# Optimization experiments

Hardware: AMD Instinct MI355X
Metric: run time of the kernel (lower is better)

The kernel has to match this reference:

```python
"""One layer of a hybrid bidirectional encoder trunk, applied to two request groups with shared weights.

Layer = [adaLN-modulated pre-RMSNorm -> parallel token mixers (differential attention with T5 relative bias + QK-norm,
bidirectional chunked GLA) from ONE combined input projection -> per-branch projection to D_MODEL -> per-channel
sigmoid-gated merge -> ONE output projection -> adaLN gate + residual] then
[adaLN-modulated pre-RMSNorm -> squared-ReLU MLP -> adaLN gate + residual].

Inputs:  x_prompt (BATCH, SEQ, D_MODEL), x_sample (DEC_BATCH, DEC_SEQ, D_MODEL),
         c_prompt (BATCH, D_MODEL), c_sample (DEC_BATCH, D_MODEL), weights (per-layer weights stacked on a DEPTH axis).
Outputs: (y_prompt (BATCH, SEQ, D_MODEL), y_sample (DEC_BATCH, DEC_SEQ, D_MODEL)).
"""
import math
import jax, jax.numpy as jnp
from jax import lax
import numpy as np

D_MODEL = 1024
BATCH = 1
SEQ = 16384
DEPTH = 1
DEC_BATCH = 16
DEC_SEQ = 2048

HEAD_DIM_A = 64
V_DIM_A = 2 * HEAD_DIM_A
N_HEADS_A = D_MODEL // V_DIM_A
D_A = N_HEADS_A * V_DIM_A
QK_A = N_HEADS_A * 2 * HEAD_DIM_A
Q_BLOCK = 128
N_HEADS_B = 4
DK_B = D_MODEL // 2
DV_B = D_MODEL
KEY_DIM_B = DK_B // N_HEADS_B
V_DIM_B = DV_B // N_HEADS_B
GATE_RANK = 16
GATE_NORM = 16.0
CHUNK = 64
N_BUCKETS = 32
MAX_DISTANCE = 128
D_FF = 4 * D_MODEL
EPS = 1e-6

IN_SPLIT = [QK_A, QK_A, D_A, DK_B, DK_B, DV_B, DV_B, GATE_RANK, GATE_RANK, D_MODEL, D_MODEL]
IN_OFFSETS = [int(v) for v in np.cumsum(IN_SPLIT)[:-1]]
D_IN = int(sum(IN_SPLIT))


def rms_norm(x, g):
    xf = x.astype(jnp.float32)
    y = xf * lax.rsqrt(jnp.mean(xf * xf, axis=-1, keepdims=True) + EPS)
    return (y * g.astype(jnp.float32)).astype(x.dtype)


def t5_bucket(rel):
    """Bidirectional T5 bucket of rel = key_pos - query_pos (int32)."""
    nb = N_BUCKETS // 2
    max_exact = nb // 2
    ret = (rel > 0).astype(jnp.int32) * nb
    n = jnp.abs(rel)
    nf = jnp.maximum(n, 1).astype(jnp.float32)
    large = max_exact + (jnp.log(nf / max_exact) / math.log(MAX_DISTANCE / max_exact)
                         * (nb - max_exact)).astype(jnp.int32)
    large = jnp.minimum(large, nb - 1)
    return ret + jnp.where(n < max_exact, n, large)


def diff_attention(q, k, v, lam, rel_bias):
    """q, k: (B,S,H,2,dh) QK-normed; v: (B,S,H,dv); returns (B,S,H,dv).
    Full bidirectional attention, swept over 128-query blocks."""
    B, S = q.shape[0], q.shape[1]
    nblk = S // Q_BLOCK
    scale = HEAD_DIM_A ** -0.5
    qb = q.reshape(B, nblk, Q_BLOCK, N_HEADS_A, 2, HEAD_DIM_A).transpose(1, 0, 2, 3, 4, 5)
    kpos = jnp.arange(S, dtype=jnp.int32)
    vf = v.astype(jnp.float32)

    def one_block(args):
        q_blk, i = args
        qpos = i * Q_BLOCK + jnp.arange(Q_BLOCK, dtype=jnp.int32)
        bias = rel_bias[t5_bucket(kpos[None, :] - qpos[:, None])]
        bias = bias.transpose(2, 0, 1).astype(jnp.float32)
        s = jnp.einsum('bqhmd,bkhmd->bmhqk', q_blk, k).astype(jnp.float32) * scale + bias
        p = jax.nn.softmax(s, axis=-1)
        w = p[:, 0] - lam * p[:, 1]
        return jnp.einsum('bhqk,bkhd->bqhd', w, vf)

    o = lax.map(one_block, (qb, jnp.arange(nblk, dtype=jnp.int32)))
    return o.transpose(1, 0, 2, 3, 4).reshape(B, S, N_HEADS_A, V_DIM_A)


def gla_scan(q, k, v, g):
    """One-direction chunked GLA. q,k,g: (B,S,H,dk) float32 (g = log decay <= 0); v: (B,S,H,dv).
    Recurrence S_t = diag(exp g_t) S_{t-1} + k_t v_t^T, o_t = q_t S_t."""
    B, S, H, dk = q.shape
    dv = v.shape[-1]
    nc = S // CHUNK

    def to_chunks(t):
        return t.reshape(B, nc, CHUNK, H, t.shape[-1]).transpose(1, 0, 3, 2, 4)

    mask = jnp.tril(jnp.ones((CHUNK, CHUNK), dtype=bool))[:, :, None]

    def step(state, inp):
        qc, kc, vc, gc = inp
        b = jnp.cumsum(gc, axis=2)
        o_inter = jnp.einsum('bhcd,bhde->bhce', qc * jnp.exp(b), state)
        diff = b[:, :, :, None, :] - b[:, :, None, :, :]
        decay = jnp.where(mask, jnp.exp(jnp.minimum(diff, 0.0)), 0.0)
        a = jnp.einsum('bhid,bhjd,bhijd->bhij', qc, kc, decay)
        o = o_inter + jnp.einsum('bhij,bhje->bhie', a, vc)
        b_last = b[:, :, -1:, :]
        state = (jnp.exp(b_last[:, :, 0, :, None]) * state
                 + jnp.einsum('bhjd,bhje->bhde', kc * jnp.exp(b_last - b), vc))
        return state, o

    s0 = jnp.zeros((B, H, dk, dv), jnp.float32)
    _, o = lax.scan(step, s0, (to_chunks(q), to_chunks(k), to_chunks(v), to_chunks(g)))
    return o.transpose(1, 0, 3, 2, 4).reshape(B, S, H, dv)


def bidirectional_gla(q, k, v, g_fwd, g_bwd):
    o_f = gla_scan(q, k, v, g_fwd)
    flip = lambda t: jnp.flip(t, axis=1)
    o_b = flip(gla_scan(flip(q), flip(k), flip(v), flip(g_bwd)))
    return o_f + o_b


def encoder_layer(x, c, layer_idx, rel_bias, w_ada, b_ada, norm1_g, w_in, q_norm_g, k_norm_g,
                  lam_q1, lam_k1, lam_q2, lam_k2, subln_g, w_gate_f, b_gate_f, w_gate_b, b_gate_b,
                  gla_norm_g, w_branch_a, w_branch_b, w_out, norm2_g, w_up, w_down):
    B, S, _ = x.shape
    mod = jax.nn.silu(c) @ w_ada + b_ada
    shift1, scale1, gate1, shift2, scale2, gate2 = jnp.split(mod, 6, axis=-1)

    h = rms_norm(x, norm1_g) * (1.0 + scale1[:, None]) + shift1[:, None]
    proj = h @ w_in
    qa, ka, va, qg, kg, vg, og, lr_f, lr_b, ga, gb = jnp.split(proj, IN_OFFSETS, axis=-1)

    lambda_init = 0.8 - 0.6 * math.exp(-0.3 * layer_idx)
    lam = (jnp.exp(jnp.sum(lam_q1.astype(jnp.float32) * lam_k1.astype(jnp.float32)))
           - jnp.exp(jnp.sum(lam_q2.astype(jnp.float32) * lam_k2.astype(jnp.float32))) + lambda_init)
    qa = rms_norm(qa.reshape(B, S, N_HEADS_A, 2, HEAD_DIM_A), q_norm_g)
    ka = rms_norm(ka.reshape(B, S, N_HEADS_A, 2, HEAD_DIM_A), k_norm_g)
    oa = diff_attention(qa, ka, va.reshape(B, S, N_HEADS_A, V_DIM_A), lam, rel_bias)
    oa = (rms_norm(oa, subln_g) * (1.0 - lambda_init)).astype(x.dtype)
    ya = oa.reshape(B, S, D_A) @ w_branch_a

    f32 = jnp.float32
    g_f = jax.nn.log_sigmoid((lr_f @ w_gate_f + b_gate_f).astype(f32)) / GATE_NORM
    g_b = jax.nn.log_sigmoid((lr_b @ w_gate_b + b_gate_b).astype(f32)) / GATE_NORM
    hk = lambda t: t.reshape(B, S, N_HEADS_B, KEY_DIM_B)
    ob = bidirectional_gla(hk(qg.astype(f32)) * KEY_DIM_B ** -0.5, hk(kg.astype(f32)),
                           vg.astype(f32).reshape(B, S, N_HEADS_B, V_DIM_B), hk(g_f), hk(g_b))
    ob = rms_norm(ob, gla_norm_g) * jax.nn.silu(og.astype(f32)).reshape(B, S, N_HEADS_B, V_DIM_B)
    yb = ob.astype(x.dtype).reshape(B, S, DV_B) @ w_branch_b

    merged = jax.nn.sigmoid(ga) * ya + jax.nn.sigmoid(gb) * yb
    x = x + gate1[:, None] * (merged @ w_out)

    h2 = rms_norm(x, norm2_g) * (1.0 + scale2[:, None]) + shift2[:, None]
    u = jax.nn.relu(h2 @ w_up)
    x = x + gate2[:, None] * ((u * u) @ w_down)
    return x


def setup_inputs(seed: int = 0) -> dict:
    key = jax.random.key(seed)
    ks = jax.random.split(key, 32)
    nrm = lambda k, shape, s: jax.random.normal(k, shape, jnp.float32) * s
    L = DEPTH
    return {
        "x_prompt": nrm(ks[0], (BATCH, SEQ, D_MODEL), 1.0),
        "x_sample": nrm(ks[1], (DEC_BATCH, DEC_SEQ, D_MODEL), 1.0),
        "c_prompt": nrm(ks[2], (BATCH, D_MODEL), 1.0),
        "c_sample": nrm(ks[3], (DEC_BATCH, D_MODEL), 1.0),
        "rel_bias": nrm(ks[4], (N_BUCKETS, N_HEADS_A), 0.5),
        "w_ada": nrm(ks[5], (L, D_MODEL, 6 * D_MODEL), 0.2 * D_MODEL ** -0.5),
        "b_ada": nrm(ks[6], (L, 6 * D_MODEL), 0.02),
        "norm1_g": 1.0 + nrm(ks[7], (L, D_MODEL), 0.02),
        "w_in": nrm(ks[8], (L, D_MODEL, D_IN), D_MODEL ** -0.5),
        "q_norm_g": 1.0 + nrm(ks[9], (L, HEAD_DIM_A), 0.02),
        "k_norm_g": 1.0 + nrm(ks[10], (L, HEAD_DIM_A), 0.02),
        "lam_q1": nrm(ks[11], (L, HEAD_DIM_A), 0.1),
        "lam_k1": nrm(ks[12], (L, HEAD_DIM_A), 0.1),
        "lam_q2": nrm(ks[13], (L, HEAD_DIM_A), 0.1),
        "lam_k2": nrm(ks[14], (L, HEAD_DIM_A), 0.1),
        "subln_g": 1.0 + nrm(ks[15], (L, V_DIM_A), 0.02),
        "w_gate_f": nrm(ks[16], (L, GATE_RANK, DK_B), GATE_RANK ** -0.5),
        "b_gate_f": nrm(ks[17], (L, DK_B), 0.1),
        "w_gate_b": nrm(ks[18], (L, GATE_RANK, DK_B), GATE_RANK ** -0.5),
        "b_gate_b": nrm(ks[19], (L, DK_B), 0.1),
        "gla_norm_g": 1.0 + nrm(ks[20], (L, V_DIM_B), 0.02),
        "w_branch_a": nrm(ks[21], (L, D_A, D_MODEL), D_A ** -0.5),
        "w_branch_b": nrm(ks[22], (L, DV_B, D_MODEL), DV_B ** -0.5),
        "w_out": nrm(ks[23], (L, D_MODEL, D_MODEL), D_MODEL ** -0.5),
        "norm2_g": 1.0 + nrm(ks[24], (L, D_MODEL), 0.02),
        "w_up": nrm(ks[25], (L, D_MODEL, D_FF), D_MODEL ** -0.5),
        "w_down": nrm(ks[26], (L, D_FF, D_MODEL), D_FF ** -0.5),
    }


def reference(x_prompt, x_sample, c_prompt, c_sample, rel_bias, w_ada, b_ada, norm1_g, w_in,
              q_norm_g, k_norm_g, lam_q1, lam_k1, lam_q2, lam_k2, subln_g, w_gate_f, b_gate_f,
              w_gate_b, b_gate_b, gla_norm_g, w_branch_a, w_branch_b, w_out, norm2_g, w_up, w_down):
    def run_trunk(x, c):
        for l in range(DEPTH):
            x = encoder_layer(x, c, l, rel_bias, w_ada[l], b_ada[l], norm1_g[l], w_in[l],
                              q_norm_g[l], k_norm_g[l], lam_q1[l], lam_k1[l], lam_q2[l], lam_k2[l],
                              subln_g[l], w_gate_f[l], b_gate_f[l], w_gate_b[l], b_gate_b[l],
                              gla_norm_g[l], w_branch_a[l], w_branch_b[l], w_out[l], norm2_g[l],
                              w_up[l], w_down[l])
        return x

    y_prompt = run_trunk(x_prompt, c_prompt)
    y_sample = run_trunk(x_sample, c_sample)
    return (y_prompt, y_sample)
```

## Files before the change

### kernel.hip

```cpp
#include <hip/hip_runtime.h>
#include <hip/hip_cooperative_groups.h>
#include <cstdint>
#include <cstdio>
namespace cg = cooperative_groups;

#ifndef ONE_LAUNCH
#define ONE_LAUNCH 1
#endif

#define DI __device__ __forceinline__
typedef unsigned short bf16_t;
typedef short bf16x8 __attribute__((ext_vector_type(8)));
typedef float f32x16 __attribute__((ext_vector_type(16)));
typedef float f32x4 __attribute__((ext_vector_type(4)));
typedef float f32x2 __attribute__((ext_vector_type(2)));
typedef unsigned u32x4 __attribute__((ext_vector_type(4)));
typedef unsigned u32x2 __attribute__((ext_vector_type(2)));
typedef __bf16 bf16v2 __attribute__((ext_vector_type(2)));
#define OPAQUE(x) asm volatile("" : "+v"(x))
__shared__ int g_wave_tab[64];
__device__ __forceinline__ unsigned hw_slot() { return (unsigned)__builtin_amdgcn_s_getreg((5 << 11) | 4) & 63u; }
__device__ __forceinline__ void TID_init() { if ((threadIdx.x & 63) == 0) g_wave_tab[hw_slot()] = (int)(threadIdx.x >> 6); __syncthreads(); }
__device__ __forceinline__ int TID() {
  int lane = (int)__builtin_amdgcn_mbcnt_hi(~0u, __builtin_amdgcn_mbcnt_lo(~0u, 0u));
  int t = g_wave_tab[hw_slot()] * 64 + lane; asm volatile("" : "+v"(t)); return t;
}
#define MFMA32(a, b, c) __builtin_amdgcn_mfma_f32_32x32x16_bf16((a), (b), (c), 0, 0, 0)

constexpr int TOKG = 16384;
constexpr int NPROJ = 6144;
constexpr float EPSN = 1e-6f;
constexpr float LOG2E = 1.4426950408889634f;
constexpr float QSCALE = 0.125f * LOG2E;

constexpr size_t MiB = 1024 * 1024;
constexpr size_t OFF_WIN = 0;
constexpr size_t OFF_WA = OFF_WIN + (size_t)8320 * 1024 * 2;
constexpr size_t OFF_WB = OFF_WA + 2 * MiB;
constexpr size_t OFF_WO = OFF_WB + 2 * MiB;
constexpr size_t OFF_WUP = OFF_WO + 2 * MiB;
constexpr size_t OFF_WDN = OFF_WUP + 8 * MiB;
constexpr size_t OFF_MOD = OFF_WDN + 8 * MiB;
constexpr size_t OFF_MISC = OFF_MOD + 512 * 1024;
constexpr size_t OFF_BAR = OFF_MISC + 4096;
constexpr size_t OFF_H = OFF_MISC + 32768;
constexpr size_t OFF_PROJ = OFF_H + 32 * MiB;
constexpr size_t OFF_VAT = OFF_PROJ + 192 * MiB;
constexpr size_t OFF_VGT = OFF_VAT + 32 * MiB;
constexpr size_t OFF_LR = OFF_VGT + 32 * MiB;
constexpr size_t OFF_GQ = OFF_LR + 2 * MiB;
constexpr size_t OFF_GK = OFF_GQ + 32 * MiB;
constexpr size_t OFF_GKT = OFF_GK + 32 * MiB;
constexpr size_t OFF_GE = OFF_GKT + 32 * MiB;
constexpr size_t OFF_OA = OFF_GE + 1 * MiB;
constexpr size_t OFF_OA2 = OFF_OA + 32 * MiB;
constexpr size_t WS_TOTAL = OFF_OA2 + 32 * MiB;

struct Params {
  const float *x_prompt, *x_sample, *c_prompt, *c_sample, *rel_bias, *w_ada, *b_ada, *norm1_g, *w_in, *q_norm_g, *k_norm_g,
      *lam_q1, *lam_k1, *lam_q2, *lam_k2, *subln_g, *w_gate_f, *b_gate_f, *w_gate_b, *b_gate_b, *gla_norm_g, *w_branch_a,
      *w_branch_b, *w_out, *norm2_g, *w_up, *w_down;
  float* out;
  char* ws;
};

DI float bf2f(bf16_t v) { return __uint_as_float(((unsigned)v) << 16); }
DI unsigned pk_bf16(float lo, float hi) { f32x2 v = {lo, hi}; bf16v2 b = __builtin_convertvector(v, bf16v2); return __builtin_bit_cast(unsigned, b); }
DI bf16_t f2bf(float x) { return (bf16_t)(pk_bf16(x, 0.f) & 0xffffu); }
DI int crow(int r, int h) { return (r & 3) + 8 * (r >> 2) + 4 * h; }
DI float sigmoidf_(float x) { return 1.f / (1.f + __expf(-x)); }
DI int permpos(int t) { return (t & ~12) | ((t & 4) << 1) | ((t & 8) >> 1); }
template <int M> DI float xor_swz(float v) { return __int_as_float(__builtin_amdgcn_ds_swizzle(__float_as_int(v), 0x1F | (M << 10))); }
DI float half_sum32(float v) {
  v += xor_swz<1>(v); v += xor_swz<2>(v); v += xor_swz<4>(v); v += xor_swz<8>(v); v += xor_swz<16>(v); return v;
}
DI float half_swap_sum(float v) { auto r = __builtin_amdgcn_permlane32_swap(__float_as_uint(v), __float_as_uint(v), false, false); return __uint_as_float(r[0]) + __uint_as_float(r[1]); }
DI float wave_sum64(float v) { return half_swap_sum(half_sum32(v)); }
DI void zero_acc(f32x16 (&acc)[2][2]) {
#pragma unroll
  for (int a = 0; a < 2; ++a)
#pragma unroll
    for (int b = 0; b < 2; ++b)
#pragma unroll
      for (int r = 0; r < 16; ++r) acc[a][b][r] = 0.f;
}

struct GroupInfo { int S, nseq, b0; const float* x; float* out; };
DI GroupInfo group_info(const Params& p, int g) {
  GroupInfo gi;
  if (g == 0) { gi.S = 16384; gi.nseq = 1; gi.b0 = 0; gi.x = p.x_prompt; }
  else { gi.S = 2048; gi.nseq = 8; gi.b0 = 1 + (g - 1) * 8; gi.x = p.x_sample + (size_t)(g - 1) * TOKG * 1024; }
  gi.out = p.out + (size_t)g * TOKG * 1024;
  return gi;
}
DI int row_batch(const GroupInfo& gi, int row) { return gi.b0 + (gi.nseq == 1 ? 0 : (row >> 11)); }

template <bool SWAP>
DI void gemm_tile(const bf16_t* __restrict__ A, int lda, const bf16_t* __restrict__ Bt, int ldb, int K, f32x16 (&acc)[2][2], bf16_t* As, bf16_t* Bs) {
  const int tid = TID(), lane = tid & 63, wave = tid >> 6, wm = wave >> 1, wn = wave & 1;
  const int lr = tid >> 3, lc = (tid & 7) * 8;
  const bf16_t* ga = A + (size_t)lr * lda + lc;
  const bf16_t* gb = Bt + (size_t)lr * ldb + lc;
  u32x4 ra0[4], rb0[4], ra1[4], rb1[4];
#pragma unroll
  for (int i = 0; i < 4; ++i) { ra0[i] = *(const u32x4*)(ga + (size_t)(32 * i) * lda); rb0[i] = *(const u32x4*)(gb + (size_t)(32 * i) * ldb); }
#pragma unroll
  for (int i = 0; i < 4; ++i) { ra1[i] = *(const u32x4*)(ga + (size_t)(32 * i) * lda + 64); rb1[i] = *(const u32x4*)(gb + (size_t)(32 * i) * ldb + 64); }
  const int fr = lane & 31, fk = (lane >> 5) * 8;
  const bf16_t* pa = As + (wm * 64 + fr) * 72 + fk;
  const bf16_t* pb = Bs + (wn * 64 + fr) * 72 + fk;
  auto compute = [&]() __attribute__((always_inline)) {
#pragma unroll
    for (int s = 0; s < 4; ++s) {
      const bf16x8 a0 = *(const bf16x8*)(pa + s * 16), a1 = *(const bf16x8*)(pa + 32 * 72 + s * 16);
      const bf16x8 b0 = *(const bf16x8*)(pb + s * 16), b1 = *(const bf16x8*)(pb + 32 * 72 + s * 16);
      if (SWAP) {
        acc[0][0] = MFMA32(b0, a0, acc[0][0]); acc[0][1] = MFMA32(b1, a0, acc[0][1]);
        acc[1][0] = MFMA32(b0, a1, acc[1][0]); acc[1][1] = MFMA32(b1, a1, acc[1][1]);
      } else {
        acc[0][0] = MFMA32(a0, b0, acc[0][0]); acc[0][1] = MFMA32(a0, b1, acc[0][1]);
        acc[1][0] = MFMA32(a1, b0, acc[1][0]); acc[1][1] = MFMA32(a1, b1, acc[1][1]);
      }
    }
  };
  for (int k0 = 0; k0 < K; k0 += 128) {
    __syncthreads();
#pragma unroll
    for (int i = 0; i < 4; ++i) { *(u32x4*)(As + (lr + 32 * i) * 72 + lc) = ra0[i]; *(u32x4*)(Bs + (lr + 32 * i) * 72 + lc) = rb0[i]; }
    __syncthreads();
    if (k0 + 128 < K) {
#pragma unroll
      for (int i = 0; i < 4; ++i) { ra0[i] = *(const u32x4*)(ga + (size_t)(32 * i) * lda + k0 + 128); rb0[i] = *(const u32x4*)(gb + (size_t)(32 * i) * ldb + k0 + 128); }
    }
    compute();
    __syncthreads();
#pragma unroll
    for (int i = 0; i < 4; ++i) { *(u32x4*)(As + (lr + 32 * i) * 72 + lc) = ra1[i]; *(u32x4*)(Bs + (lr + 32 * i) * 72 + lc) = rb1[i]; }
    __syncthreads();
    if (k0 + 192 < K) {
#pragma unroll
      for (int i = 0; i < 4; ++i) { ra1[i] = *(const u32x4*)(ga + (size_t)(32 * i) * lda + k0 + 192); rb1[i] = *(const u32x4*)(gb + (size_t)(32 * i) * ldb + k0 + 192); }
    }
    compute();
  }
}

struct TileSched {
  int j, step, total, NT, xcd, simple;
  DI TileSched(int bid, int nb, int NT_) {
    NT = NT_;
    if ((nb & 7) == 0) { xcd = bid & 7; j = bid >> 3; step = nb >> 3; total = 16 * NT; simple = 0; }
    else { xcd = 0; j = bid; step = nb; total = 128 * NT; simple = 1; }
  }
  DI bool next(int& mt, int& nt) {
    if (j >= total) return false;
    if (simple) { mt = j & 127; nt = j >> 7; }
    else { const int half = j / (8 * NT), jj = j - half * 8 * NT; mt = xcd * 16 + half * 8 + (jj & 7); nt = jj >> 3; }
    j += step; return true;
  }
};

DI int win_src_col(int n) { return n < 6144 ? n : (n < 8192 ? n + 32 : (n < 8224 ? n - 2048 : -1)); }

DI void transpose_tile(const float* __restrict__ W, int ldw, bf16_t* __restrict__ Wt, int K, int kt, int nt, bool is_win, float* sm) {
  const int tid = TID(), c = tid & 63, r0 = tid >> 6;
  const int n = nt * 64 + c; const int src = is_win ? win_src_col(n) : n;
  __syncthreads();
#pragma unroll
  for (int i = 0; i < 16; ++i) { const int k = r0 + 4 * i; sm[k * 65 + c] = (src >= 0) ? W[(size_t)(kt * 64 + k) * ldw + src] : 0.f; }
  __syncthreads();
#pragma unroll
  for (int i = 0; i < 16; ++i) { const int nn = r0 + 4 * i; Wt[(size_t)(nt * 64 + nn) * K + kt * 64 + c] = f2bf(sm[c * 65 + nn]); }
}

DI void mod_item(const Params& p, int cgi, char* smem) {
  float* tab = (float*)smem;
  float* red = tab + 17 * 512;
  float* mod = (float*)(p.ws + OFF_MOD);
  const int tid = TID(), cl = tid & 63, kq = tid >> 6, col = cgi * 64 + cl;
  float acc[17];
#pragma unroll
  for (int b = 0; b < 17; ++b) acc[b] = 0.f;
  for (int pass = 0; pass < 2; ++pass) {
    __syncthreads();
    for (int i = tid; i < 17 * 512; i += 256) {
      const int b = i >> 9, k = pass * 512 + (i & 511);
      const float cv = (b == 0) ? p.c_prompt[k] : p.c_sample[(b - 1) * 1024 + k];
      tab[i] = cv / (1.f + __expf(-cv));
    }
    __syncthreads();
    for (int kk = 0; kk < 128; kk += 16) {
      float w[16];
#pragma unroll
      for (int u = 0; u < 16; ++u) w[u] = p.w_ada[(size_t)(pass * 512 + kq * 128 + kk + u) * 6144 + col];
#pragma unroll
      for (int u = 0; u < 16; ++u) {
        const int k = kq * 128 + kk + u;
#pragma unroll
        for (int b = 0; b < 17; ++b) acc[b] += tab[b * 512 + k] * w[u];
      }
    }
  }
  __syncthreads();
#pragma unroll
  for (int b = 0; b < 17; ++b) red[(kq * 17 + b) * 64 + cl] = acc[b];
  __syncthreads();
  for (int i = tid; i < 17 * 64; i += 256) {
    const int b = i >> 6, c = i & 63;
    const float s = red[(0 * 17 + b) * 64 + c] + red[(1 * 17 + b) * 64 + c] + red[(2 * 17 + b) * 64 + c] + red[(3 * 17 + b) * 64 + c];
    mod[b * 6144 + cgi * 64 + c] = s + p.b_ada[cgi * 64 + c];
  }
}

DI void phase_prologue(const Params& p, char* smem, int bid, int nb) {
  constexpr int N0 = 96, N1 = N0 + 2080, N2 = N1 + 256, N3 = N2 + 256, N4 = N3 + 256, N5 = N4 + 1024, N6 = N5 + 1024;
  for (int it = bid; it < N6 + 1; it += nb) {
    if (it < N0) mod_item(p, it, smem);
    else if (it < N1) { const int t = it - N0; transpose_tile(p.w_in, 8224, (bf16_t*)(p.ws + OFF_WIN), 1024, t & 15, t >> 4, true, (float*)smem); }
    else if (it < N2) { const int t = it - N1; transpose_tile(p.w_branch_a, 1024, (bf16_t*)(p.ws + OFF_WA), 1024, t & 15, t >> 4, false, (float*)smem); }
    else if (it < N3) { const int t = it - N2; transpose_tile(p.w_branch_b, 1024, (bf16_t*)(p.ws + OFF_WB), 1024, t & 15, t >> 4, false, (float*)smem); }
    else if (it < N4) { const int t = it - N3; transpose_tile(p.w_out, 1024, (bf16_t*)(p.ws + OFF_WO), 1024, t & 15, t >> 4, false, (float*)smem); }
    else if (it < N5) { const int t = it - N4; transpose_tile(p.w_up, 4096, (bf16_t*)(p.ws + OFF_WUP), 1024, t & 15, t >> 4, false, (float*)smem); }
    else if (it < N6) { const int t = it - N5; transpose_tile(p.w_down, 1024, (bf16_t*)(p.ws + OFF_WDN), 4096, t & 63, t >> 6, false, (float*)smem); }
    else {
      int* ctr = (int*)(p.ws + OFF_MISC);
      if (TID() < 64) ctr[TID()] = 0;
      if (TID() >= 64 && TID() < 128) {
        const int l = TID() - 64;
        float a = p.lam_q1[l] * p.lam_k1[l], b = p.lam_q2[l] * p.lam_k2[l];
        a = wave_sum64(a); b = wave_sum64(b);
        if (l == 0) *(float*)(p.ws + OFF_MISC + 1024) = __expf(a) - __expf(b) + 0.2f;
      }
    }
  }
}

DI void phase_modnorm(const Params& p, int g, const float* xin, const float* gvec, int shift_off, int scale_off, int bid, int nb) {
  const GroupInfo gi = group_info(p, g);
  const float* mod = (const float*)(p.ws + OFF_MOD);
  bf16_t* hout = (bf16_t*)(p.ws + OFF_H);
  const int lane = TID() & 63, wave = TID() >> 6;
  for (int row = bid * 4 + wave; row < TOKG; row += nb * 4) {
    const int b = row_batch(gi, row);
    const float* xr = xin + (size_t)row * 1024;
    f32x4 v[4]; float ss = 0.f;
#pragma unroll
    for (int i = 0; i < 4; ++i) { v[i] = *(const f32x4*)(xr + i * 256 + lane * 4); ss += v[i][0] * v[i][0] + v[i][1] * v[i][1] + v[i][2] * v[i][2] + v[i][3] * v[i][3]; }
    ss = wave_sum64(ss);
    const float rs = rsqrtf(ss * (1.f / 1024.f) + EPSN);
#pragma unroll
    for (int i = 0; i < 4; ++i) {
      const int c = i * 256 + lane * 4;
      const f32x4 gv = *(const f32x4*)(gvec + c), sc = *(const f32x4*)(mod + b * 6144 + scale_off + c), sh = *(const f32x4*)(mod + b * 6144 + shift_off + c);
      f32x4 y;
#pragma unroll
      for (int e = 0; e < 4; ++e) y[e] = v[i][e] * rs * gv[e] * (1.f + sc[e]) + sh[e];
      u32x2 o; o.x = pk_bf16(y[0], y[1]); o.y = pk_bf16(y[2], y[3]);
      *(u32x2*)(hout + (size_t)row * 1024 + c) = o;
    }
  }
}

DI void phase_gemm1(const Params& p, int g, char* smem, int bid, int nb) {
  bf16_t* As = (bf16_t*)smem; bf16_t* Bs = As + 128 * 72;
  const bf16_t* H = (const bf16_t*)(p.ws + OFF_H); const bf16_t* W = (const bf16_t*)(p.ws + OFF_WIN);
  bf16_t* proj = (bf16_t*)(p.ws + OFF_PROJ); bf16_t* vaT = (bf16_t*)(p.ws + OFF_VAT); bf16_t* vgT = (bf16_t*)(p.ws + OFF_VGT);
  float* lrb = (float*)(p.ws + OFF_LR);
  TileSched ts(bid, nb, 65);
  int mt, nt;
  while (ts.next(mt, nt)) {
    f32x16 acc[2][2]; zero_acc(acc);
    const bool swp = (nt >= 16 && nt < 24) || (nt >= 32 && nt < 40);
    const bf16_t* A = H + (size_t)mt * 128 * 1024; const bf16_t* B = W + (size_t)nt * 128 * 1024;
    if (swp) gemm_tile<true>(A, 1024, B, 1024, 1024, acc, As, Bs); else gemm_tile<false>(A, 1024, B, 1024, 1024, acc, As, Bs);
    const int t_ = TID(); int wm = t_ >> 7, wn = (t_ >> 6) & 1, h = (t_ >> 5) & 1, l31 = t_ & 31;
    const int row0 = mt * 128;
    bf16_t* projt = proj + (size_t)row0 * NPROJ;
    if (nt < 16) {
      const float* gn = (nt < 8) ? p.q_norm_g : p.k_norm_g; const float sc = (nt < 8) ? QSCALE : 1.f;
      const float g0 = gn[l31] * sc, g1 = gn[32 + l31] * sc;
#pragma unroll
      for (int mi = 0; mi < 2; ++mi)
#pragma unroll
        for (int r = 0; r < 16; ++r) {
          const float a0 = acc[mi][0][r], a1 = acc[mi][1][r];
          const float ss = half_sum32(a0 * a0 + a1 * a1);
          const float rs = rsqrtf(ss * (1.f / 64.f) + EPSN);
          bf16_t* dst = projt + (wm * 64 + mi * 32 + crow(r, h)) * NPROJ + nt * 128 + wn * 64 + l31;
          dst[0] = f2bf(a0 * rs * g0); dst[32] = f2bf(a1 * rs * g1);
        }
    } else if (nt < 24) {
#pragma unroll
      for (int mi = 0; mi < 2; ++mi) {
        const int pp = permpos(row0 + wm * 64 + mi * 32 + l31);
#pragma unroll
        for (int ni = 0; ni < 2; ++ni)
#pragma unroll
          for (int r = 0; r < 16; ++r) { const int n = (nt - 16) * 128 + wn * 64 + ni * 32 + crow(r, h); vaT[(size_t)n * TOKG + pp] = f2bf(acc[mi][ni][r]); }
      }
    } else if (nt < 40 && nt >= 32) {
#pragma unroll
      for (int mi = 0; mi < 2; ++mi) {
        const int tok = row0 + wm * 64 + mi * 32 + l31, chunk = tok >> 6, tk = tok & 63;
#pragma unroll
        for (int ni = 0; ni < 2; ++ni)
#pragma unroll
          for (int r = 0; r < 16; ++r) {
            const int n = (nt - 32) * 128 + wn * 64 + ni * 32 + crow(r, h); const int hd = n >> 8, dv = n & 255;
            vgT[((size_t)(hd * 256 + chunk) * 256 + dv) * 64 + tk] = f2bf(acc[mi][ni][r]);
          }
      }
    } else if (nt < 64) {
      const int coff = (nt < 32) ? nt * 128 - 1024 : nt * 128 - 2048;
      const int mode = (nt < 32) ? 0 : (nt < 48 ? 1 : 2);
#pragma unroll
      for (int mi = 0; mi < 2; ++mi)
#pragma unroll
        for (int ni = 0; ni < 2; ++ni)
#pragma unroll
          for (int r = 0; r < 16; ++r) {
            float v = acc[mi][ni][r];
            if (mode == 1) v = v * sigmoidf_(v); else if (mode == 2) v = sigmoidf_(v);
            projt[(wm * 64 + mi * 32 + crow(r, h)) * NPROJ + coff + wn * 64 + ni * 32 + l31] = f2bf(v);
          }
    } else {
      if (wn == 0) {
#pragma unroll
        for (int mi = 0; mi < 2; ++mi)
#pragma unroll
          for (int r = 0; r < 16; ++r) (lrb + (size_t)row0 * 32)[(wm * 64 + mi * 32 + crow(r, h)) * 32 + l31] = acc[mi][0][r];
      }
    }
  }
}

DI float logsig16(float z) { return (fminf(z, 0.f) - __logf(1.f + __expf(-fabsf(z)))) * (1.f / 16.f); }

DI void phase_gla_prep(const Params& p, int g, char* smem, int bid, int nb) {
  float* lrs = (float*)smem;
  float* tot = lrs + 1024;
  const bf16_t* proj = (const bf16_t*)(p.ws + OFF_PROJ); const float* lrb = (const float*)(p.ws + OFF_LR);
  bf16_t* gq = (bf16_t*)(p.ws + OFF_GQ); bf16_t* gk = (bf16_t*)(p.ws + OFF_GK); bf16_t* gkt = (bf16_t*)(p.ws + OFF_GKT); float* ge = (float*)(p.ws + OFF_GE);
  const int tid = TID(), d = tid & 127, half = tid >> 7;
  for (int item = bid; item < 2048; item += nb) {
    const int c = item & 255, head = (item >> 8) & 3, dir = item >> 10, dd = head * 128 + d;
    __syncthreads();
#pragma unroll
    for (int i = 0; i < 4; ++i) { const int idx = tid + 256 * i; lrs[idx] = lrb[(size_t)(c * 64 + (idx >> 4)) * 32 + dir * 16 + (idx & 15)]; }
    const float* wgp = dir ? p.w_gate_b : p.w_gate_f;
    float wg[16];
#pragma unroll
    for (int r = 0; r < 16; ++r) wg[r] = wgp[r * 512 + dd];
    const float bg = (dir ? p.b_gate_b : p.b_gate_f)[dd];
    __syncthreads();
    float tsum = 0.f;
    for (int tt = 0; tt < 32; ++tt) {
      const float* l = lrs + (half * 32 + tt) * 16; float z = bg;
#pragma unroll
      for (int r = 0; r < 16; ++r) z += l[r] * wg[r];
      tsum += logsig16(z);
    }
    tot[half * 128 + d] = tsum;
    __syncthreads();
    const float t0 = tot[d], t1 = tot[128 + d], TOTAL = t0 + t1;
    float run = half ? t0 : 0.f;
    const size_t blk = (size_t)((dir * 4 + head) * 256 + c);
    bf16_t* kd = gkt + (blk * 128 + d) * 64 + half * 32;
#pragma unroll 1
    for (int q = 0; q < 4; ++q) {
      unsigned kp[4];
#pragma unroll
      for (int t8 = 0; t8 < 8; ++t8) {
        const int t = half * 32 + q * 8 + t8;
        const float* l = lrs + t * 16; float z = bg;
#pragma unroll
        for (int r = 0; r < 16; ++r) z += l[r] * wg[r];
        const float gv = logsig16(z);
        const float b = dir ? (TOTAL - run) : (run + gv);
        run += gv;
        const size_t tg = (size_t)c * 64 + t;
        const float qv = bf2f(proj[tg * NPROJ + 2048 + dd]), kv = bf2f(proj[tg * NPROJ + 2560 + dd]);
        const float qt = qv * __expf(b) * 0.08838834764831845f, kt = kv * __expf(-b);
        gq[(blk * 64 + t) * 128 + d] = f2bf(qt);
        const bf16_t kb = f2bf(kt);
        gk[(blk * 64 + t) * 128 + d] = kb;
        if (t8 & 1) kp[t8 >> 1] |= ((unsigned)kb) << 16; else kp[t8 >> 1] = kb;
      }
      u32x4 v = {kp[0], kp[1], kp[2], kp[3]}; *(u32x4*)(kd + 8 * q) = v;
    }
    if (half == 0) ge[blk * 128 + d] = __expf(TOTAL);
  }
}

DI void gla_scan_unit(const Params& p, int g, int u, char* smem) {
  const GroupInfo gi = group_info(p, g);
  bf16_t* St = (bf16_t*)smem;
  bf16_t* Am = St + 64 * 136;
  const int slice = u & 3, dir = (u >> 2) & 1, head = (u >> 3) & 3, seq = u >> 5;
  const int nchunk = gi.S >> 6, chunk0 = seq * nchunk;
  const int tid = TID(), lane = tid & 63, wave = tid >> 6, wi = wave >> 1, wd = wave & 1, h = lane >> 5, l31 = lane & 31;
  const bf16_t* gq = (const bf16_t*)(p.ws + OFF_GQ); const bf16_t* gk = (const bf16_t*)(p.ws + OFF_GK); const bf16_t* gkt = (const bf16_t*)(p.ws + OFF_GKT);
  const float* ge = (const float*)(p.ws + OFF_GE); const bf16_t* vgT = (const bf16_t*)(p.ws + OFF_VGT);
  bf16_t* od = (bf16_t*)gi.out + (size_t)dir * TOKG * 1024;
  __syncthreads();
  for (int i = tid; i < 64 * 136 / 2; i += 256) ((unsigned*)St)[i] = 0u;
  f32x16 Sacc[2];
#pragma unroll
  for (int t = 0; t < 2; ++t)
#pragma unroll
    for (int r = 0; r < 16; ++r) Sacc[t][r] = 0.f;
  __syncthreads();
  for (int step = 0; step < nchunk; ++step) {
    const int cgk = chunk0 + (dir ? nchunk - 1 - step : step);
    const size_t blk = (size_t)((dir * 4 + head) * 256 + cgk);
    const bf16_t* gq_c = gq + blk * 8192; const bf16_t* gk_c = gk + blk * 8192; const bf16_t* gkt_c = gkt + blk * 8192;
    const bf16_t* vt_c = vgT + ((size_t)(head * 256 + cgk) * 256 + slice * 64) * 64;
    const float* e_c = ge + blk * 128;
    bf16x8 qf[8], kf[8], vf[4];
#pragma unroll
    for (int s = 0; s < 8; ++s) { qf[s] = *(const bf16x8*)(gq_c + (wi * 32 + l31) * 128 + s * 16 + h * 8); kf[s] = *(const bf16x8*)(gk_c + (wd * 32 + l31) * 128 + s * 16 + h * 8); }
#pragma unroll
    for (int s = 0; s < 4; ++s) vf[s] = *(const bf16x8*)(vt_c + (wd * 32 + l31) * 64 + s * 16 + h * 8);
    f32x16 X;
#pragma unroll
    for (int r = 0; r < 16; ++r) X[r] = 0.f;
#pragma unroll
    for (int s = 0; s < 8; ++s) X = MFMA32(kf[s], qf[s], X);
    {
      const int gi_ = wi * 32 + l31;
#pragma unroll
      for (int q4 = 0; q4 < 4; ++q4) {
        float v[4];
#pragma unroll
        for (int e = 0; e < 4; ++e) { const int gj = wd * 32 + 8 * q4 + 4 * h + e; const bool keep = dir ? (gj >= gi_) : (gj <= gi_); v[e] = keep ? X[4 * q4 + e] : 0.f; }
        u32x2 o; o.x = pk_bf16(v[0], v[1]); o.y = pk_bf16(v[2], v[3]);
        *(u32x2*)(Am + gi_ * 72 + wd * 32 + 8 * q4 + 4 * h) = o;
      }
    }
    f32x16 o;
#pragma unroll
    for (int r = 0; r < 16; ++r) o[r] = 0.f;
#pragma unroll
    for (int s = 0; s < 8; ++s) { const bf16x8 sf = *(const bf16x8*)(St + (wd * 32 + l31) * 136 + s * 16 + h * 8); o = MFMA32(qf[s], sf, o); }
    __syncthreads();
#pragma unroll
    for (int s = 0; s < 4; ++s) { const bf16x8 af = *(const bf16x8*)(Am + (wi * 32 + l31) * 72 + s * 16 + h * 8); o = MFMA32(af, vf[s], o); }
    {
      const size_t tokb = (size_t)cgk * 64 + wi * 32;
#pragma unroll
      for (int r = 0; r < 16; ++r) od[(tokb + crow(r, h)) * 1024 + head * 256 + slice * 64 + wd * 32 + l31] = f2bf(o[r]);
    }
#pragma unroll
    for (int t = 0; t < 2; ++t) {
      const int dkb = 2 * wi + t;
#pragma unroll
      for (int s = 0; s < 4; ++s) { const bf16x8 ktf = *(const bf16x8*)(gkt_c + (dkb * 32 + l31) * 64 + s * 16 + h * 8); Sacc[t] = MFMA32(ktf, vf[s], Sacc[t]); }
#pragma unroll
      for (int q4 = 0; q4 < 4; ++q4) { const f32x4 ev = *(const f32x4*)(e_c + dkb * 32 + 8 * q4 + 4 * h);
#pragma unroll
        for (int e = 0; e < 4; ++e) Sacc[t][4 * q4 + e] *= ev[e]; }
    }
    __syncthreads();
#pragma unroll
    for (int t = 0; t < 2; ++t) {
      const int dkb = 2 * wi + t;
#pragma unroll
      for (int q4 = 0; q4 < 4; ++q4) {
        u32x2 w; w.x = pk_bf16(Sacc[t][4 * q4], Sacc[t][4 * q4 + 1]); w.y = pk_bf16(Sacc[t][4 * q4 + 2], Sacc[t][4 * q4 + 3]);
        *(u32x2*)(St + (wd * 32 + l31) * 136 + dkb * 32 + 8 * q4 + 4 * h) = w;
      }
    }
    __syncthreads();
  }
}

DI int t5_bucket(int rel) {
  const int n = rel < 0 ? -rel : rel; int b;
  if (n < 8) b = n; else b = 8 + (n >= 12) + (n >= 16) + (n >= 23) + (n >= 32) + (n >= 46) + (n >= 64) + (n >= 91);
  if (b > 15) b = 15;
  return b + (rel > 0 ? 16 : 0);
}

DI void attn_item(const Params& p, int g, int seq, int hd, int qt, int m, char* smem) {
  const GroupInfo gi = group_info(p, g);
  const int S = gi.S;
  const int sb = seq * S, q0 = qt * 128;
  bf16_t* Ks = (bf16_t*)smem;
  bf16_t* Vs = Ks + 2 * 32 * 72;
  float* tab = (float*)(Vs + 2 * 128 * 40);
  const bf16_t* proj = (const bf16_t*)(p.ws + OFF_PROJ); const bf16_t* vaT = (const bf16_t*)(p.ws + OFF_VAT); bf16_t* oa = (bf16_t*)(p.ws + (m ? OFF_OA2 : OFF_OA));
  const int tid = TID(), lane = tid & 63, wave = tid >> 6, h_ = lane >> 5, l31_ = lane & 31;
  __syncthreads();
  for (int i = tid; i < 257; i += 256) tab[i] = p.rel_bias[t5_bucket(i - 128) * 8 + hd] * LOG2E;
  const bf16_t* qrow = proj + (size_t)(sb + q0 + wave * 32 + l31_) * NPROJ + hd * 128 + h_ * 8;
  const int kr0 = tid >> 3, kc = (tid & 7) * 8;
  const int vr0 = tid >> 2, vc = (tid & 3) * 8;
  const bf16_t* vsrc = vaT + (size_t)(hd * 128 + vr0) * TOKG + sb + vc;
  const int nsteps = S >> 5;
  const int qw0 = q0 + wave * 32;
  {
    bf16x8 qf[4];
#pragma unroll
    for (int s = 0; s < 4; ++s) qf[s] = *(const bf16x8*)(qrow + m * 64 + s * 16);
    f32x16 O[4];
#pragma unroll
    for (int dt = 0; dt < 4; ++dt)
#pragma unroll
      for (int r = 0; r < 16; ++r) O[dt][r] = 0.f;
    float ls = 0.f;
    const bf16_t* ksrc = proj + (size_t)(sb + kr0) * NPROJ + 1024 + hd * 128 + m * 64 + kc;
    u32x4 rkA, rvA0, rvA1;
    auto load_tile = [&](int t, u32x4& k, u32x4& v0, u32x4& v1) __attribute__((always_inline)) {
      k = *(const u32x4*)(ksrc + (size_t)(t * 32) * NPROJ);
      v0 = *(const u32x4*)(vsrc + t * 32); v1 = *(const u32x4*)(vsrc + t * 32 + (size_t)64 * TOKG);
    };
    auto store_tile = [&](int buf, const u32x4& k, const u32x4& v0, const u32x4& v1) __attribute__((always_inline)) {
      bf16_t* Kn = Ks + buf * 32 * 72; bf16_t* Vn = Vs + buf * 128 * 40;
      *(u32x4*)(Kn + kr0 * 72 + kc) = k;
      *(u32x4*)(Vn + vr0 * 40 + vc) = v0; *(u32x4*)(Vn + (vr0 + 64) * 40 + vc) = v1;
    };
    auto compute = [&](int st, int buf) __attribute__((always_inline)) {
      const int k0 = st * 32, h = h_, l31 = l31_;
      const bf16_t* Kb = Ks + buf * 32 * 72; const bf16_t* Vb = Vs + buf * 128 * 40;
      const int rmin = k0 - (qw0 + 31), rmax = k0 + 31 - qw0;
      const int rel0 = k0 - (qw0 + l31) + 128;
      f32x16 X;
#pragma unroll
      for (int r = 0; r < 16; ++r) X[r] = 0.f;
#pragma unroll
      for (int s = 0; s < 4; ++s) { const bf16x8 kf = *(const bf16x8*)(Kb + l31 * 72 + s * 16 + h * 8); X = MFMA32(kf, qf[s], X); }
      if (rmin >= 128 || rmax <= -128) {
        const float bc = (rmin >= 128) ? tab[256] : tab[0];
#pragma unroll
        for (int r = 0; r < 16; ++r) X[r] = __builtin_amdgcn_exp2f(X[r] + bc);
      } else {
#pragma unroll
        for (int r = 0; r < 16; ++r) { int idx = rel0 + crow(r, h); idx = idx < 0 ? 0 : (idx > 256 ? 256 : idx); X[r] = __builtin_amdgcn_exp2f(X[r] + tab[idx]); }
      }
      float sum = 0.f;
#pragma unroll
      for (int r = 0; r < 16; ++r) sum += X[r];
      ls += sum;
      bf16x8 pf[2];
#pragma unroll
      for (int s2 = 0; s2 < 2; ++s2) {
        u32x4 w; w.x = pk_bf16(X[8 * s2], X[8 * s2 + 1]); w.y = pk_bf16(X[8 * s2 + 2], X[8 * s2 + 3]); w.z = pk_bf16(X[8 * s2 + 4], X[8 * s2 + 5]); w.w = pk_bf16(X[8 * s2 + 6], X[8 * s2 + 7]);
        pf[s2] = __builtin_bit_cast(bf16x8, w);
      }
#pragma unroll
      for (int s2 = 0; s2 < 2; ++s2)
#pragma unroll
        for (int dt = 0; dt < 4; ++dt) {
          const bf16x8 vf = *(const bf16x8*)(Vb + (dt * 32 + l31) * 40 + s2 * 16 + h * 8);
          O[dt] = MFMA32(pf[s2], vf, O[dt]);
        }
    };
    load_tile(0, rkA, rvA0, rvA1);
    __syncthreads();
    store_tile(0, rkA, rvA0, rvA1);
    load_tile(1, rkA, rvA0, rvA1);
    __syncthreads();
    for (int st = 0; st < nsteps; st += 2) {
      compute(st, 0);
      store_tile(1, rkA, rvA0, rvA1);
      if (st + 2 < nsteps) load_tile(st + 2, rkA, rvA0, rvA1);
      __syncthreads();
      compute(st + 1, 1);
      if (st + 2 < nsteps) store_tile(0, rkA, rvA0, rvA1);
      if (st + 3 < nsteps) load_tile(st + 3, rkA, rvA0, rvA1);
      __syncthreads();
    }
    ls = half_swap_sum(ls);
    int h = h_, l31 = l31_; OPAQUE(h); OPAQUE(l31);
    bf16_t* obase = oa + (size_t)(sb + q0 + wave * 32) * 1024 + hd * 128 + l31;
    const float inv = 1.f / ls;
#pragma unroll
    for (int r = 0; r < 16; ++r) {
      const float a = __shfl(inv, crow(r, h));
#pragma unroll
      for (int dt = 0; dt < 4; ++dt) obase[crow(r, h) * 1024 + dt * 32] = f2bf(O[dt][r] * a);
      asm volatile("" ::: "memory");
    }
  }
}

DI void phase_mixers(const Params& p, int gc, char* smem, int* s_item, int bid) {
  const int g = gc & 3;
  const GroupInfo gi = group_info(p, g);
  const int x = bid & 7;
  int* ctr = (int*)(p.ws + OFF_MISC) + gc * 8 + x;
  const int nscan_x = gi.nseq * 4, total = nscan_x + 256, nq = gi.S >> 7;
  for (;;) {
    __syncthreads();
    if (TID() == 0) *s_item = atomicAdd(ctr, 1);
    __syncthreads();
    const int item = *s_item;
    if (item >= total) break;
    if (item < nscan_x) gla_scan_unit(p, g, x * nscan_x + item, smem);
    else { const int ai = item - nscan_x, idx = ai >> 1; attn_item(p, g, idx / nq, x, idx % nq, ai & 1, smem); }
  }
}

DI void unpack8(const u32x4& v, float (&f)[8]) {
  f[0] = __uint_as_float(v.x << 16); f[1] = __uint_as_float(v.x & 0xffff0000u); f[2] = __uint_as_float(v.y << 16); f[3] = __uint_as_float(v.y & 0xffff0000u);
  f[4] = __uint_as_float(v.z << 16); f[5] = __uint_as_float(v.z & 0xffff0000u); f[6] = __uint_as_float(v.w << 16); f[7] = __uint_as_float(v.w & 0xffff0000u);
}
DI u32x4 pack8(const float (&f)[8]) { u32x4 v; v.x = pk_bf16(f[0], f[1]); v.y = pk_bf16(f[2], f[3]); v.z = pk_bf16(f[4], f[5]); v.w = pk_bf16(f[6], f[7]); return v; }

DI void phase_gla_norm(const Params& p, int g, int bid, int nb) {
  const GroupInfo gi = group_info(p, g);
  const bf16_t* of = (const bf16_t*)gi.out; const bf16_t* ob = of + (size_t)TOKG * 1024;
  const bf16_t* proj = (const bf16_t*)(p.ws + OFF_PROJ); bf16_t* dst = (bf16_t*)(p.ws + OFF_H);
  bf16_t* oa = (bf16_t*)(p.ws + OFF_OA); const bf16_t* oa2 = (const bf16_t*)(p.ws + OFF_OA2);
  const float lam = *(const float*)(p.ws + OFF_MISC + 1024);
  const int lane = TID() & 63, wave = TID() >> 6;
  float gn[16], sg[16];
#pragma unroll
  for (int e = 0; e < 16; ++e) { gn[e] = p.gla_norm_g[(lane & 15) * 16 + e]; sg[e] = p.subln_g[(lane & 7) * 16 + e] * 0.8f; }
  for (int tok = bid * 4 + wave; tok < TOKG; tok += nb * 4) {
    const size_t base = (size_t)tok * 1024 + lane * 16;
    const u32x4 f0 = *(const u32x4*)(of + base), f1 = *(const u32x4*)(of + base + 8), b0 = *(const u32x4*)(ob + base), b1 = *(const u32x4*)(ob + base + 8);
    const u32x4 g0 = *(const u32x4*)(proj + (size_t)tok * NPROJ + 3072 + lane * 16), g1 = *(const u32x4*)(proj + (size_t)tok * NPROJ + 3072 + lane * 16 + 8);
    const u32x4 a0 = *(const u32x4*)(oa + base), a1 = *(const u32x4*)(oa + base + 8), c0 = *(const u32x4*)(oa2 + base), c1 = *(const u32x4*)(oa2 + base + 8);
    float v[16], w[16], t[8], og[16];
    unpack8(f0, t);
#pragma unroll
    for (int e = 0; e < 8; ++e) v[e] = t[e];
    unpack8(f1, t);
#pragma unroll
    for (int e = 0; e < 8; ++e) v[8 + e] = t[e];
    unpack8(b0, t);
#pragma unroll
    for (int e = 0; e < 8; ++e) v[e] += t[e];
    unpack8(b1, t);
#pragma unroll
    for (int e = 0; e < 8; ++e) v[8 + e] += t[e];
    unpack8(g0, t);
#pragma unroll
    for (int e = 0; e < 8; ++e) og[e] = t[e];
    unpack8(g1, t);
#pragma unroll
    for (int e = 0; e < 8; ++e) og[8 + e] = t[e];
    unpack8(a0, t);
#pragma unroll
    for (int e = 0; e < 8; ++e) w[e] = t[e];
    unpack8(a1, t);
#pragma unroll
    for (int e = 0; e < 8; ++e) w[8 + e] = t[e];
    unpack8(c0, t);
#pragma unroll
    for (int e = 0; e < 8; ++e) w[e] -= lam * t[e];
    unpack8(c1, t);
#pragma unroll
    for (int e = 0; e < 8; ++e) w[8 + e] -= lam * t[e];
    float s1 = 0.f, s2 = 0.f;
#pragma unroll
    for (int e = 0; e < 16; ++e) { s1 += v[e] * v[e]; s2 += w[e] * w[e]; }
    s1 += xor_swz<1>(s1); s2 += xor_swz<1>(s2); s1 += xor_swz<2>(s1); s2 += xor_swz<2>(s2);
    s1 += xor_swz<4>(s1); s2 += xor_swz<4>(s2); s1 += xor_swz<8>(s1);
    const float r1 = rsqrtf(s1 * (1.f / 256.f) + EPSN), r2 = rsqrtf(s2 * (1.f / 128.f) + EPSN);
    float o1[8], o2[8];
#pragma unroll
    for (int e = 0; e < 8; ++e) { o1[e] = v[e] * r1 * gn[e] * og[e]; o2[e] = v[8 + e] * r1 * gn[8 + e] * og[8 + e]; }
    *(u32x4*)(dst + base) = pack8(o1); *(u32x4*)(dst + base + 8) = pack8(o2);
#pragma unroll
    for (int e = 0; e < 8; ++e) { o1[e] = w[e] * r2 * sg[e]; o2[e] = w[8 + e] * r2 * sg[8 + e]; }
    *(u32x4*)(oa + base) = pack8(o1); *(u32x4*)(oa + base + 8) = pack8(o2);
  }
}

DI void phase_merge(const Params& p, int g, char* smem, int bid, int nb) {
  bf16_t* As = (bf16_t*)smem; bf16_t* Bs = As + 128 * 72;
  const bf16_t* OA = (const bf16_t*)(p.ws + OFF_OA); const bf16_t* OB = (const bf16_t*)(p.ws + OFF_H);
  const bf16_t* WA = (const bf16_t*)(p.ws + OFF_WA); const bf16_t* WB = (const bf16_t*)(p.ws + OFF_WB);
  const bf16_t* proj = (const bf16_t*)(p.ws + OFF_PROJ); bf16_t* mg = (bf16_t*)(p.ws + OFF_GQ);
  TileSched ts(bid, nb, 8);
  int mt, nt;
  while (ts.next(mt, nt)) {
    f32x16 acc[2][2]; zero_acc(acc);
    gemm_tile<false>(OA + (size_t)mt * 128 * 1024, 1024, WA + (size_t)nt * 128 * 1024, 1024, 1024, acc, As, Bs);
    const int t_ = TID(); int wm = t_ >> 7, wn = (t_ >> 6) & 1, h = (t_ >> 5) & 1, l31 = t_ & 31;
    const bf16_t* pt = proj + (size_t)mt * 128 * NPROJ; bf16_t* mgt = mg + (size_t)mt * 128 * 1024;
#pragma unroll
    for (int mi = 0; mi < 2; ++mi)
#pragma unroll
      for (int ni = 0; ni < 2; ++ni)
#pragma unroll
        for (int r = 0; r < 16; ++r) {
          const int off = (wm * 64 + mi * 32 + crow(r, h)) * NPROJ + nt * 128 + wn * 64 + ni * 32 + l31;
          const float sga = bf2f(pt[off + 4096]), sgb = fmaxf(bf2f(pt[off + 5120]), 1e-20f);
          acc[mi][ni][r] *= sga / sgb;
          if ((r & 3) == 3) asm volatile("" ::: "memory");
        }
    gemm_tile<false>(OB + (size_t)mt * 128 * 1024, 1024, WB + (size_t)nt * 128 * 1024, 1024, 1024, acc, As, Bs);
    OPAQUE(wm); OPAQUE(wn); OPAQUE(h); OPAQUE(l31);
#pragma unroll
    for (int mi = 0; mi < 2; ++mi)
#pragma unroll
      for (int ni = 0; ni < 2; ++ni)
#pragma unroll
        for (int r = 0; r < 16; ++r) {
          const int rl = wm * 64 + mi * 32 + crow(r, h), cl = nt * 128 + wn * 64 + ni * 32 + l31;
          mgt[rl * 1024 + cl] = f2bf(acc[mi][ni][r] * fmaxf(bf2f(pt[rl * NPROJ + cl + 5120]), 1e-20f));
          if ((r & 3) == 3) asm volatile("" ::: "memory");
        }
  }
}

DI void phase_outproj(const Params& p, int g, char* smem, int bid, int nb) {
  const GroupInfo gi = group_info(p, g);
  bf16_t* As = (bf16_t*)smem; bf16_t* Bs = As + 128 * 72;
  const bf16_t* MG = (const bf16_t*)(p.ws + OFF_GQ); const bf16_t* WO = (const bf16_t*)(p.ws + OFF_WO);
  const float* mod = (const float*)(p.ws + OFF_MOD);
  TileSched ts(bid, nb, 8);
  int mt, nt;
  while (ts.next(mt, nt)) {
    f32x16 acc[2][2]; zero_acc(acc);
    gemm_tile<false>(MG + (size_t)mt * 128 * 1024, 1024, WO + (size_t)nt * 128 * 1024, 1024, 1024, acc, As, Bs);
    const int t_ = TID(); int wm = t_ >> 7, wn = (t_ >> 6) & 1, h = (t_ >> 5) & 1, l31 = t_ & 31;
    const int b = row_batch(gi, mt * 128);
    const float* xt = gi.x + (size_t)mt * 128 * 1024; float* ot = gi.out + (size_t)mt * 128 * 1024;
#pragma unroll
    for (int ni = 0; ni < 2; ++ni) {
      const int col = nt * 128 + wn * 64 + ni * 32 + l31;
      const float gt = mod[b * 6144 + 2048 + col];
#pragma unroll
      for (int mi = 0; mi < 2; ++mi) {
#pragma unroll
        for (int r = 0; r < 16; ++r) {
          const int off = (wm * 64 + mi * 32 + crow(r, h)) * 1024 + col;
          ot[off] = xt[off] + gt * acc[mi][ni][r];
        }
        asm volatile("" ::: "memory");
      }
    }
  }
}

DI void phase_up(const Params& p, int g, char* smem, int bid, int nb) {
  bf16_t* As = (bf16_t*)smem; bf16_t* Bs = As + 128 * 72;
  const bf16_t* H2 = (const bf16_t*)(p.ws + OFF_H); const bf16_t* WU = (const bf16_t*)(p.ws + OFF_WUP); bf16_t* U = (bf16_t*)(p.ws + OFF_PROJ);
  TileSched ts(bid, nb, 32);
  int mt, nt;
  while (ts.next(mt, nt)) {
    f32x16 acc[2][2]; zero_acc(acc);
    gemm_tile<false>(H2 + (size_t)mt * 128 * 1024, 1024, WU + (size_t)nt * 128 * 1024, 1024, 1024, acc, As, Bs);
    const int t_ = TID(); int wm = t_ >> 7, wn = (t_ >> 6) & 1, h = (t_ >> 5) & 1, l31 = t_ & 31;
#pragma unroll
    for (int mi = 0; mi < 2; ++mi)
#pragma unroll
      for (int ni = 0; ni < 2; ++ni)
#pragma unroll
        for (int r = 0; r < 16; ++r) {
          const float v = fmaxf(acc[mi][ni][r], 0.f);
          (U + (size_t)mt * 128 * 4096)[(wm * 64 + mi * 32 + crow(r, h)) * 4096 + nt * 128 + wn * 64 + ni * 32 + l31] = f2bf(v * v);
        }
  }
}

DI void phase_down(const Params& p, int g, char* smem, int bid, int nb) {
  const GroupInfo gi = group_info(p, g);
  bf16_t* As = (bf16_t*)smem; bf16_t* Bs = As + 128 * 72;
  const bf16_t* U = (const bf16_t*)(p.ws + OFF_PROJ); const bf16_t* WD = (const bf16_t*)(p.ws + OFF_WDN);
  const float* mod = (const float*)(p.ws + OFF_MOD);
  TileSched ts(bid, nb, 8);
  int mt, nt;
  while (ts.next(mt, nt)) {
    f32x16 acc[2][2]; zero_acc(acc);
    gemm_tile<false>(U + (size_t)mt * 128 * 4096, 4096, WD + (size_t)nt * 128 * 4096, 4096, 4096, acc, As, Bs);
    const int t_ = TID(); int wm = t_ >> 7, wn = (t_ >> 6) & 1, h = (t_ >> 5) & 1, l31 = t_ & 31;
    const int b = row_batch(gi, mt * 128);
    float* ot = gi.out + (size_t)mt * 128 * 1024;
#pragma unroll
    for (int ni = 0; ni < 2; ++ni) {
      const int col = nt * 128 + wn * 64 + ni * 32 + l31;
      const float gt = mod[b * 6144 + 5120 + col];
#pragma unroll
      for (int mi = 0; mi < 2; ++mi) {
#pragma unroll
        for (int r = 0; r < 16; ++r) {
          const int off = (wm * 64 + mi * 32 + crow(r, h)) * 1024 + col;
          ot[off] += gt * acc[mi][ni][r];
        }
        asm volatile("" ::: "memory");
      }
    }
  }
}


#define XB_TMO      128
#define XB_XCNT(j)  (256  + 64 * (j))
#define XB_XSUB(j)  (1280 + 64 * (j))
#define XB_XGEN(j)  (2304 + 64 * (j))
#define XB_TOP      3328
#define XB_TOPGEN   3392
#define XCD_BAR_WORDS 3456
#define XB_SPIN_CAP (1u << 20)
#define LAS __attribute__((address_space(3)))
DI unsigned xb_ld(unsigned* p) { return __hip_atomic_load(p, __ATOMIC_RELAXED, __HIP_MEMORY_SCOPE_AGENT); }
DI unsigned xb_add(unsigned* p, unsigned v) { return __hip_atomic_fetch_add(p, v, __ATOMIC_RELAXED, __HIP_MEMORY_SCOPE_AGENT); }
DI unsigned xb_xcc_id() { return (unsigned)__builtin_amdgcn_s_getreg((3 << 11) | 20) & 0xFu; }
#define XB_SPIN(cond, bar) do { unsigned _sp = 0; while (cond) { __builtin_amdgcn_s_sleep(1); \
    if ((++_sp & 255u) == 0u) { if (xb_ld(&(bar)[XB_TMO])) break; if (_sp > XB_SPIN_CAP) { atomicAdd(&(bar)[XB_TMO], 1u); break; } } } } while (0)
struct XcdBarrier { unsigned* bar; unsigned x; volatile LAS unsigned* st; };
DI XcdBarrier xcd_barrier_post(unsigned* bar, volatile LAS unsigned* st) {
  XcdBarrier b; b.bar = bar; b.x = xb_xcc_id(); b.st = st;
  if (TID() == 0) (void)xb_add(&bar[XB_XCNT(b.x)], 1u);
  return b;
}
DI void xcd_barrier_complete(unsigned* bar, unsigned x, unsigned& nloc, unsigned& nx) {
  const unsigned G = gridDim.x * gridDim.y * gridDim.z;
  unsigned sum, cnt, mine, sp = 0u;
  for (;;) {
    sum = 0u; cnt = 0u; mine = 0u;
#pragma unroll
    for (unsigned j = 0; j < 16; ++j) { const unsigned c = xb_ld(&bar[XB_XCNT(j)]); sum += c; cnt += (c > 0u) ? 1u : 0u; mine = (j == x) ? c : mine; }
    if (sum == G) break;
    __builtin_amdgcn_s_sleep(1);
    if ((++sp & 255u) == 0u) { if (xb_ld(&bar[XB_TMO])) break; if (sp > XB_SPIN_CAP) { atomicAdd(&bar[XB_TMO], 1u); break; } }
  }
  nloc = mine > 0u ? mine : 1u; nx = cnt > 0u ? cnt : 1u;
}
DI void xcd_barrier(const XcdBarrier& b) {
  asm volatile("s_waitcnt vmcnt(0)" ::: "memory");
  __syncthreads();
  if (TID() == 0) {
    unsigned* bar = b.bar;
    __builtin_amdgcn_s_waitcnt(0);
    unsigned nloc = b.st[0], nx = b.st[1];
    if (nloc == 0u) { xcd_barrier_complete(bar, b.x, nloc, nx); b.st[0] = nloc; b.st[1] = nx; }
    const unsigned old = xb_add(&bar[XB_XSUB(b.x)], 1u);
    const unsigned gen = old / nloc;
    if (old + 1u == (gen + 1u) * nloc) {
      __builtin_amdgcn_fence(__ATOMIC_RELEASE, "agent");
      asm volatile("s_waitcnt vmcnt(0)" ::: "memory");
      const unsigned og = xb_add(&bar[XB_TOP], 1u);
      const unsigned tg = og / nx;
      if (og + 1u == (tg + 1u) * nx) xb_add(&bar[XB_TOPGEN], 1u);
      else XB_SPIN(xb_ld(&bar[XB_TOPGEN]) == tg, bar);
      __builtin_amdgcn_fence(__ATOMIC_ACQUIRE, "agent");
      xb_add(&bar[XB_XGEN(b.x)], 1u);
      asm volatile("s_waitcnt vmcnt(0)" ::: "memory");
    } else {
      XB_SPIN(xb_ld(&bar[XB_XGEN(b.x)]) == gen, bar);
      __builtin_amdgcn_fence(__ATOMIC_ACQUIRE, "agent");
      asm volatile("s_waitcnt vmcnt(0)" ::: "memory");
    }
  }
  __syncthreads();
}

constexpr int SMEM_BYTES = 17 * 512 * 4 + 4 * 17 * 64 * 4;

DI void run_phase(const Params& p, int ph, int g, char* smem, int* s_item, int bid, int nb) {
  switch (ph) {
    case 0: phase_prologue(p, smem, bid, nb); break;
    case 1: { const GroupInfo gi = group_info(p, g); phase_modnorm(p, g, gi.x, p.norm1_g, 0, 1024, bid, nb); } break;
    case 2: phase_gemm1(p, g, smem, bid, nb); break;
    case 3: phase_gla_prep(p, g, smem, bid, nb); break;
    case 4: phase_mixers(p, g, smem, s_item, bid); break;
    case 5: phase_gla_norm(p, g, bid, nb); break;
    case 6: phase_merge(p, g, smem, bid, nb); break;
    case 7: phase_outproj(p, g, smem, bid, nb); break;
    case 8: { const GroupInfo gi = group_info(p, g); phase_modnorm(p, g, gi.out, p.norm2_g, 3072, 4096, bid, nb); } break;
    case 9: phase_up(p, g, smem, bid, nb); break;
    case 10: phase_down(p, g, smem, bid, nb); break;
    default: break;
  }
}

template <int PH>
__global__ void __launch_bounds__(256, 3) k_phase(Params p, int g) {
  __shared__ __attribute__((aligned(16))) char smem[SMEM_BYTES];
  __shared__ int s_item;
  TID_init();
  run_phase(p, PH, g, smem, &s_item, blockIdx.x, gridDim.x);
}
template <int PH> static void launch_phase(const Params& p, int g, hipStream_t stream) { k_phase<PH><<<512, 256, 0, stream>>>(p, g); }

#if ONE_LAUNCH
__global__ void __launch_bounds__(256, 3) k_mega(Params p) {
  __shared__ __attribute__((aligned(16))) char smem[SMEM_BYTES];
  __shared__ int s_item;
  __shared__ uint4 xb_words;
  cg::grid_group grid = cg::this_grid();
  const int bid = blockIdx.x, nb = gridDim.x;
  TID_init();
  if (threadIdx.x == 0) xb_words = make_uint4(0u, 0u, 0u, 0u);
  __syncthreads();
  (void)xcd_barrier_post((unsigned*)(p.ws + OFF_BAR), (volatile LAS unsigned*)&xb_words);
  auto seam = [&]() __attribute__((always_inline)) {
    XcdBarrier b; b.bar = (unsigned*)(p.ws + OFF_BAR); b.x = xb_xcc_id(); b.st = (volatile LAS unsigned*)&xb_words;
    xcd_barrier(b);
  };
  run_phase(p, 0, 0, smem, &s_item, bid, nb);
  if (p.ws == nullptr) grid.sync();
  seam();
#pragma unroll 1
  for (int g = 0; g < 3; ++g) {
#pragma unroll 1
    for (int ph = (g == 0 ? 1 : 2); ph <= 10; ++ph) {
      run_phase(p, ph, g, smem, &s_item, bid, nb);
      if (ph == 10 && g < 2) run_phase(p, 1, g + 1, smem, &s_item, bid, nb);
      if (!(g == 2 && ph == 10)) seam();
    }
  }
}
#endif

extern "C" void kernel_launch(void* const* d_in, const int* in_sizes, int n_in, void* d_out, int out_size, void* d_ws, size_t ws_size, hipStream_t stream) {
  Params p{};
  const float** pp = (const float**)&p;
  for (int i = 0; i < 27; ++i) pp[i] = (const float*)d_in[i];
  p.out = (float*)d_out;
  p.ws = (char*)d_ws;
  if (ws_size < WS_TOTAL) { fprintf(stderr, "workspace too small: %zu < %zu\n", ws_size, (size_t)WS_TOTAL); return; }
#if ONE_LAUNCH
  static int grid_blocks = 0;
  if (!grid_blocks) {
    int dev = 0, cus = 0, per_cu = 0;
    hipGetDevice(&dev);
    hipDeviceGetAttribute(&cus, hipDeviceAttributeMultiprocessorCount, dev);
    hipOccupancyMaxActiveBlocksPerMultiprocessor(&per_cu, k_mega, 256, 0);
    if (per_cu > 3) per_cu = 3;
    grid_blocks = cus * per_cu;
  }
  hipMemsetAsync((char*)d_ws + OFF_MISC, 0, 32768, stream);
  void* args[] = {&p};
  hipError_t e = hipLaunchCooperativeKernel((void*)k_mega, dim3(grid_blocks), dim3(256), args, 0, stream);
  if (e != hipSuccess) fprintf(stderr, "cooperative launch failed: %s (grid %d)\n", hipGetErrorString(e), grid_blocks);
#else
  hipMemsetAsync((char*)d_ws + OFF_MISC, 0, 32768, stream);
  launch_phase<0>(p, 0, stream);
  for (int g = 0; g < 3; ++g) {
    launch_phase<1>(p, g, stream); launch_phase<2>(p, g, stream); launch_phase<3>(p, g, stream); launch_phase<4>(p, g, stream); launch_phase<5>(p, g, stream);
    launch_phase<6>(p, g, stream); launch_phase<7>(p, g, stream); launch_phase<8>(p, g, stream); launch_phase<9>(p, g, stream); launch_phase<10>(p, g, stream);
  }
#endif
}
```

Baseline: 7.577 ms.

## Double-buffer GEMM LDS, relayout K/V buffers, and drop to 2 blocks per CU

Rewrites the shared GEMM tile loop to double-buffer A/B tiles in LDS, with interleaved fragment reads, MFMAs and stores under sched_barrier control. It shrinks the combined projection buffer by moving diff-attention K and V into new blocked layouts, and restructures GLA prep, the mixer loads and the epilogues (register-prefetched residual reads). It also replaces the wave-slot TID table and DPP/swizzle reductions with threadIdx and shuffles, and moves to dynamic shared memory with launch bounds of 2 blocks per CU. The larger LDS footprint lowers occupancy in exchange for fewer barriers and better overlap. A probe hook that reruns a phase is added but disabled by default.

```diff
diff --git a/kernel.hip b/kernel.hip
--- a/kernel.hip
+++ b/kernel.hip
@@ -4,6 +4,7 @@
 #include <cstdio>
 namespace cg = cooperative_groups;
 
+#define PROBE_MODE 0
 #ifndef ONE_LAUNCH
 #define ONE_LAUNCH 1
 #endif
@@ -18,17 +19,12 @@
 typedef unsigned u32x2 __attribute__((ext_vector_type(2)));
 typedef __bf16 bf16v2 __attribute__((ext_vector_type(2)));
 #define OPAQUE(x) asm volatile("" : "+v"(x))
-__shared__ int g_wave_tab[64];
-__device__ __forceinline__ unsigned hw_slot() { return (unsigned)__builtin_amdgcn_s_getreg((5 << 11) | 4) & 63u; }
-__device__ __forceinline__ void TID_init() { if ((threadIdx.x & 63) == 0) g_wave_tab[hw_slot()] = (int)(threadIdx.x >> 6); __syncthreads(); }
-__device__ __forceinline__ int TID() {
-  int lane = (int)__builtin_amdgcn_mbcnt_hi(~0u, __builtin_amdgcn_mbcnt_lo(~0u, 0u));
-  int t = g_wave_tab[hw_slot()] * 64 + lane; asm volatile("" : "+v"(t)); return t;
-}
+__device__ __forceinline__ int TID() { int t = threadIdx.x; asm volatile("" : "+v"(t)); return t; }
 #define MFMA32(a, b, c) __builtin_amdgcn_mfma_f32_32x32x16_bf16((a), (b), (c), 0, 0, 0)
 
 constexpr int TOKG = 16384;
-constexpr int NPROJ = 6144;
+constexpr int NPROJ = 5120;
+constexpr int PQG = 1024, PKG = 1536, POG = 2048, PGA = 3072, PGB = 4096;
 constexpr float EPSN = 1e-6f;
 constexpr float LOG2E = 1.4426950408889634f;
 constexpr float QSCALE = 0.125f * LOG2E;
@@ -45,7 +41,8 @@
 constexpr size_t OFF_BAR = OFF_MISC + 4096;
 constexpr size_t OFF_H = OFF_MISC + 32768;
 constexpr size_t OFF_PROJ = OFF_H + 32 * MiB;
-constexpr size_t OFF_VAT = OFF_PROJ + 192 * MiB;
+constexpr size_t OFF_KBLK = OFF_PROJ + 160 * MiB;
+constexpr size_t OFF_VAT = OFF_KBLK + 32 * MiB;
 constexpr size_t OFF_VGT = OFF_VAT + 32 * MiB;
 constexpr size_t OFF_LR = OFF_VGT + 32 * MiB;
 constexpr size_t OFF_GQ = OFF_LR + 2 * MiB;
@@ -54,7 +51,10 @@
 constexpr size_t OFF_GE = OFF_GKT + 32 * MiB;
 constexpr size_t OFF_OA = OFF_GE + 1 * MiB;
 constexpr size_t OFF_OA2 = OFF_OA + 32 * MiB;
-constexpr size_t WS_TOTAL = OFF_OA2 + 32 * MiB;
+constexpr size_t OFF_PO = OFF_OA2 + 32 * MiB;
+constexpr size_t OFF_PL = OFF_PO + 16 * MiB;
+constexpr size_t WS_TOTAL = OFF_PL + 256 * 1024;
+constexpr int SPLIT_NS = 16, SPLIT_SP = 4;
 
 struct Params {
   const float *x_prompt, *x_sample, *c_prompt, *c_sample, *rel_bias, *w_ada, *b_ada, *norm1_g, *w_in, *q_norm_g, *k_norm_g,
@@ -62,20 +62,19 @@
       *w_branch_b, *w_out, *norm2_g, *w_up, *w_down;
   float* out;
   char* ws;
+  int probe_mode; int pad_;
 };
 
+DI void lds_barrier() { asm volatile("s_waitcnt lgkmcnt(0)\n\ts_barrier" ::: "memory"); }
 DI float bf2f(bf16_t v) { return __uint_as_float(((unsigned)v) << 16); }
 DI unsigned pk_bf16(float lo, float hi) { f32x2 v = {lo, hi}; bf16v2 b = __builtin_convertvector(v, bf16v2); return __builtin_bit_cast(unsigned, b); }
 DI bf16_t f2bf(float x) { return (bf16_t)(pk_bf16(x, 0.f) & 0xffffu); }
 DI int crow(int r, int h) { return (r & 3) + 8 * (r >> 2) + 4 * h; }
 DI float sigmoidf_(float x) { return 1.f / (1.f + __expf(-x)); }
 DI int permpos(int t) { return (t & ~12) | ((t & 4) << 1) | ((t & 8) >> 1); }
-template <int M> DI float xor_swz(float v) { return __int_as_float(__builtin_amdgcn_ds_swizzle(__float_as_int(v), 0x1F | (M << 10))); }
 DI float half_sum32(float v) {
-  v += xor_swz<1>(v); v += xor_swz<2>(v); v += xor_swz<4>(v); v += xor_swz<8>(v); v += xor_swz<16>(v); return v;
-}
-DI float half_swap_sum(float v) { auto r = __builtin_amdgcn_permlane32_swap(__float_as_uint(v), __float_as_uint(v), false, false); return __uint_as_float(r[0]) + __uint_as_float(r[1]); }
-DI float wave_sum64(float v) { return half_swap_sum(half_sum32(v)); }
+  v += __shfl_xor(v, 1); v += __shfl_xor(v, 2); v += __shfl_xor(v, 4); v += __shfl_xor(v, 8); v += __shfl_xor(v, 16); return v;
+}
 DI void zero_acc(f32x16 (&acc)[2][2]) {
 #pragma unroll
   for (int a = 0; a < 2; ++a)
@@ -95,53 +94,76 @@
 }
 DI int row_batch(const GroupInfo& gi, int row) { return gi.b0 + (gi.nseq == 1 ? 0 : (row >> 11)); }
 
+constexpr int GT_IMG = 128 * 72;
 template <bool SWAP>
-DI void gemm_tile(const bf16_t* __restrict__ A, int lda, const bf16_t* __restrict__ Bt, int ldb, int K, f32x16 (&acc)[2][2], bf16_t* As, bf16_t* Bs) {
+DI void gemm_tile(const bf16_t* __restrict__ A, int lda, const bf16_t* __restrict__ Bt, int ldb, int K, f32x16 (&acc)[2][2], bf16_t* As, bf16_t* Bs_unused) {
+  (void)Bs_unused;
   const int tid = TID(), lane = tid & 63, wave = tid >> 6, wm = wave >> 1, wn = wave & 1;
   const int lr = tid >> 3, lc = (tid & 7) * 8;
   const bf16_t* ga = A + (size_t)lr * lda + lc;
   const bf16_t* gb = Bt + (size_t)lr * ldb + lc;
   u32x4 ra0[4], rb0[4], ra1[4], rb1[4];
-#pragma unroll
-  for (int i = 0; i < 4; ++i) { ra0[i] = *(const u32x4*)(ga + (size_t)(32 * i) * lda); rb0[i] = *(const u32x4*)(gb + (size_t)(32 * i) * ldb); }
-#pragma unroll
-  for (int i = 0; i < 4; ++i) { ra1[i] = *(const u32x4*)(ga + (size_t)(32 * i) * lda + 64); rb1[i] = *(const u32x4*)(gb + (size_t)(32 * i) * ldb + 64); }
+  auto load_stage = [&](u32x4 (&ra)[4], u32x4 (&rb)[4], int t) __attribute__((always_inline)) {
+#pragma unroll
+    for (int i = 0; i < 4; ++i) { ra[i] = *(const u32x4*)(ga + (size_t)(32 * i) * lda + t * 64); rb[i] = *(const u32x4*)(gb + (size_t)(32 * i) * ldb + t * 64); }
+  };
+  auto write_stage = [&](const u32x4 (&ra)[4], const u32x4 (&rb)[4], int buf) __attribute__((always_inline)) {
+    bf16_t* Ad = As + buf * 2 * GT_IMG; bf16_t* Bd = Ad + GT_IMG;
+#pragma unroll
+    for (int i = 0; i < 4; ++i) { *(u32x4*)(Ad + (lr + 32 * i) * 72 + lc) = ra[i]; *(u32x4*)(Bd + (lr + 32 * i) * 72 + lc) = rb[i]; }
+  };
   const int fr = lane & 31, fk = (lane >> 5) * 8;
-  const bf16_t* pa = As + (wm * 64 + fr) * 72 + fk;
-  const bf16_t* pb = Bs + (wn * 64 + fr) * 72 + fk;
-  auto compute = [&]() __attribute__((always_inline)) {
-#pragma unroll
-    for (int s = 0; s < 4; ++s) {
-      const bf16x8 a0 = *(const bf16x8*)(pa + s * 16), a1 = *(const bf16x8*)(pa + 32 * 72 + s * 16);
-      const bf16x8 b0 = *(const bf16x8*)(pb + s * 16), b1 = *(const bf16x8*)(pb + 32 * 72 + s * 16);
-      if (SWAP) {
-        acc[0][0] = MFMA32(b0, a0, acc[0][0]); acc[0][1] = MFMA32(b1, a0, acc[0][1]);
-        acc[1][0] = MFMA32(b0, a1, acc[1][0]); acc[1][1] = MFMA32(b1, a1, acc[1][1]);
-      } else {
-        acc[0][0] = MFMA32(a0, b0, acc[0][0]); acc[0][1] = MFMA32(a0, b1, acc[0][1]);
-        acc[1][0] = MFMA32(a1, b0, acc[1][0]); acc[1][1] = MFMA32(a1, b1, acc[1][1]);
-      }
-    }
+  const int pao = (wm * 64 + fr) * 72 + fk, pbo = GT_IMG + (wn * 64 + fr) * 72 + fk;
+  auto frag_read = [&](bf16x8 (&f)[4], const bf16_t* pa, const bf16_t* pb, int so) __attribute__((always_inline)) {
+    f[0] = *(const bf16x8*)(pa + so); f[1] = *(const bf16x8*)(pb + so); f[2] = *(const bf16x8*)(pb + 32 * 72 + so); f[3] = *(const bf16x8*)(pa + 32 * 72 + so);
   };
-  for (int k0 = 0; k0 < K; k0 += 128) {
+  auto mfma4 = [&](const bf16x8 (&f)[4]) __attribute__((always_inline)) {
+    if (SWAP) {
+      acc[0][0] = MFMA32(f[1], f[0], acc[0][0]); acc[0][1] = MFMA32(f[2], f[0], acc[0][1]);
+      acc[1][0] = MFMA32(f[1], f[3], acc[1][0]); acc[1][1] = MFMA32(f[2], f[3], acc[1][1]);
+    } else {
+      acc[0][0] = MFMA32(f[0], f[1], acc[0][0]); acc[0][1] = MFMA32(f[0], f[2], acc[0][1]);
+      acc[1][0] = MFMA32(f[3], f[1], acc[1][0]); acc[1][1] = MFMA32(f[3], f[2], acc[1][1]);
+    }
+  };
+  auto step = [&](int buf, u32x4 (&ra)[4], u32x4 (&rb)[4], bool do_write, bool do_load, int tload) __attribute__((always_inline)) {
+    const bf16_t* pa = As + buf * 2 * GT_IMG + pao; const bf16_t* pb = As + buf * 2 * GT_IMG + pbo;
+    bf16_t* Ad = As + (buf ^ 1) * 2 * GT_IMG; bf16_t* Bd = Ad + GT_IMG;
+    bf16x8 F0[4], F1[4];
+    frag_read(F0, pa, pb, 0);
+    __builtin_amdgcn_sched_barrier(0);
+    frag_read(F1, pa, pb, 16);
+    mfma4(F0);
+    __builtin_amdgcn_sched_barrier(0);
+    frag_read(F0, pa, pb, 32);
+    mfma4(F1);
+    if (do_write) {
+#pragma unroll
+      for (int i = 0; i < 4; ++i) *(u32x4*)(Ad + (lr + 32 * i) * 72 + lc) = ra[i];
+    }
+    __builtin_amdgcn_sched_barrier(0);
+    frag_read(F1, pa, pb, 48);
+    mfma4(F0);
+    if (do_write) {
+#pragma unroll
+      for (int i = 0; i < 4; ++i) *(u32x4*)(Bd + (lr + 32 * i) * 72 + lc) = rb[i];
+    }
+    __builtin_amdgcn_sched_barrier(0);
+    mfma4(F1);
+    if (do_load) load_stage(ra, rb, tload);
+    __builtin_amdgcn_sched_barrier(0);
+  };
+  const int nk = K >> 6;
+  load_stage(ra0, rb0, 0); load_stage(ra1, rb1, 1);
+  __syncthreads();
+  write_stage(ra0, rb0, 0);
+  load_stage(ra0, rb0, 2);
+  __syncthreads();
+  for (int kt = 0; kt < nk; kt += 2) {
+    step(0, ra1, rb1, true, kt + 3 < nk, kt + 3);
     __syncthreads();
-#pragma unroll
-    for (int i = 0; i < 4; ++i) { *(u32x4*)(As + (lr + 32 * i) * 72 + lc) = ra0[i]; *(u32x4*)(Bs + (lr + 32 * i) * 72 + lc) = rb0[i]; }
+    step(1, ra0, rb0, kt + 2 < nk, kt + 4 < nk, kt + 4);
     __syncthreads();
-    if (k0 + 128 < K) {
-#pragma unroll
-      for (int i = 0; i < 4; ++i) { ra0[i] = *(const u32x4*)(ga + (size_t)(32 * i) * lda + k0 + 128); rb0[i] = *(const u32x4*)(gb + (size_t)(32 * i) * ldb + k0 + 128); }
-    }
-    compute();
-    __syncthreads();
-#pragma unroll
-    for (int i = 0; i < 4; ++i) { *(u32x4*)(As + (lr + 32 * i) * 72 + lc) = ra1[i]; *(u32x4*)(Bs + (lr + 32 * i) * 72 + lc) = rb1[i]; }
-    __syncthreads();
-    if (k0 + 192 < K) {
-#pragma unroll
-      for (int i = 0; i < 4; ++i) { ra1[i] = *(const u32x4*)(ga + (size_t)(32 * i) * lda + k0 + 192); rb1[i] = *(const u32x4*)(gb + (size_t)(32 * i) * ldb + k0 + 192); }
-    }
-    compute();
   }
 }
 
@@ -228,7 +250,8 @@
       if (TID() >= 64 && TID() < 128) {
         const int l = TID() - 64;
         float a = p.lam_q1[l] * p.lam_k1[l], b = p.lam_q2[l] * p.lam_k2[l];
-        a = wave_sum64(a); b = wave_sum64(b);
+#pragma unroll
+        for (int m = 32; m >= 1; m >>= 1) { a += __shfl_xor(a, m); b += __shfl_xor(b, m); }
         if (l == 0) *(float*)(p.ws + OFF_MISC + 1024) = __expf(a) - __expf(b) + 0.2f;
       }
     }
@@ -246,7 +269,8 @@
     f32x4 v[4]; float ss = 0.f;
 #pragma unroll
     for (int i = 0; i < 4; ++i) { v[i] = *(const f32x4*)(xr + i * 256 + lane * 4); ss += v[i][0] * v[i][0] + v[i][1] * v[i][1] + v[i][2] * v[i][2] + v[i][3] * v[i][3]; }
-    ss = wave_sum64(ss);
+#pragma unroll
+    for (int m = 32; m >= 1; m >>= 1) ss += __shfl_xor(ss, m);
     const float rs = rsqrtf(ss * (1.f / 1024.f) + EPSN);
 #pragma unroll
     for (int i = 0; i < 4; ++i) {
@@ -264,8 +288,9 @@
 DI void phase_gemm1(const Params& p, int g, char* smem, int bid, int nb) {
   bf16_t* As = (bf16_t*)smem; bf16_t* Bs = As + 128 * 72;
   const bf16_t* H = (const bf16_t*)(p.ws + OFF_H); const bf16_t* W = (const bf16_t*)(p.ws + OFF_WIN);
-  bf16_t* proj = (bf16_t*)(p.ws + OFF_PROJ); bf16_t* vaT = (bf16_t*)(p.ws + OFF_VAT); bf16_t* vgT = (bf16_t*)(p.ws + OFF_VGT);
+  bf16_t* proj = (bf16_t*)(p.ws + OFF_PROJ); bf16_t* vaT = (bf16_t*)(p.ws + OFF_VAT); bf16_t* vgT = (bf16_t*)(p.ws + OFF_VGT); bf16_t* kblk = (bf16_t*)(p.ws + OFF_KBLK);
   float* lrb = (float*)(p.ws + OFF_LR);
+  const int lane = TID() & 63, wave = TID() >> 6, wm_ = wave >> 1, wn_ = wave & 1, h_ = lane >> 5, l31_ = lane & 31;
   TileSched ts(bid, nb, 65);
   int mt, nt;
   while (ts.next(mt, nt)) {
@@ -273,30 +298,35 @@
     const bool swp = (nt >= 16 && nt < 24) || (nt >= 32 && nt < 40);
     const bf16_t* A = H + (size_t)mt * 128 * 1024; const bf16_t* B = W + (size_t)nt * 128 * 1024;
     if (swp) gemm_tile<true>(A, 1024, B, 1024, 1024, acc, As, Bs); else gemm_tile<false>(A, 1024, B, 1024, 1024, acc, As, Bs);
-    const int t_ = TID(); int wm = t_ >> 7, wn = (t_ >> 6) & 1, h = (t_ >> 5) & 1, l31 = t_ & 31;
+    int wm = wm_, wn = wn_, h = h_, l31 = l31_; OPAQUE(wm); OPAQUE(wn); OPAQUE(h); OPAQUE(l31);
     const int row0 = mt * 128;
     bf16_t* projt = proj + (size_t)row0 * NPROJ;
     if (nt < 16) {
       const float* gn = (nt < 8) ? p.q_norm_g : p.k_norm_g; const float sc = (nt < 8) ? QSCALE : 1.f;
       const float g0 = gn[l31] * sc, g1 = gn[32 + l31] * sc;
 #pragma unroll
-      for (int mi = 0; mi < 2; ++mi)
+      for (int mi = 0; mi < 2; ++mi) {
+        bf16_t* kt = kblk + ((size_t)((nt - 8) * 2 + wn) * 512 + ((row0 + wm * 64 + mi * 32) >> 5)) * 2048 + l31;
 #pragma unroll
         for (int r = 0; r < 16; ++r) {
           const float a0 = acc[mi][0][r], a1 = acc[mi][1][r];
           const float ss = half_sum32(a0 * a0 + a1 * a1);
           const float rs = rsqrtf(ss * (1.f / 64.f) + EPSN);
-          bf16_t* dst = projt + (wm * 64 + mi * 32 + crow(r, h)) * NPROJ + nt * 128 + wn * 64 + l31;
+          bf16_t* dst = (nt < 8) ? (projt + (wm * 64 + mi * 32 + crow(r, h)) * NPROJ + nt * 128 + wn * 64 + l31) : (kt + crow(r, h) * 64);
           dst[0] = f2bf(a0 * rs * g0); dst[32] = f2bf(a1 * rs * g1);
         }
+      }
     } else if (nt < 24) {
 #pragma unroll
       for (int mi = 0; mi < 2; ++mi) {
-        const int pp = permpos(row0 + wm * 64 + mi * 32 + l31);
+        const int tok = row0 + wm * 64 + mi * 32 + l31, pp = permpos(tok) & 31, tile = tok >> 5;
 #pragma unroll
         for (int ni = 0; ni < 2; ++ni)
 #pragma unroll
-          for (int r = 0; r < 16; ++r) { const int n = (nt - 16) * 128 + wn * 64 + ni * 32 + crow(r, h); vaT[(size_t)n * TOKG + pp] = f2bf(acc[mi][ni][r]); }
+          for (int r = 0; r < 16; ++r) {
+            const int n = (nt - 16) * 128 + wn * 64 + ni * 32 + crow(r, h); const int hd = n >> 7, dv = n & 127;
+            vaT[((size_t)(hd * 512 + tile) * 128 + dv) * 32 + pp] = f2bf(acc[mi][ni][r]);
+          }
       }
     } else if (nt < 40 && nt >= 32) {
 #pragma unroll
@@ -311,7 +341,7 @@
           }
       }
     } else if (nt < 64) {
-      const int coff = (nt < 32) ? nt * 128 - 1024 : nt * 128 - 2048;
+      const int coff = (nt < 32) ? nt * 128 - 2048 : nt * 128 - 3072;
       const int mode = (nt < 32) ? 0 : (nt < 48 ? 1 : 2);
 #pragma unroll
       for (int mi = 0; mi < 2; ++mi)
@@ -365,29 +395,27 @@
     const float t0 = tot[d], t1 = tot[128 + d], TOTAL = t0 + t1;
     float run = half ? t0 : 0.f;
     const size_t blk = (size_t)((dir * 4 + head) * 256 + c);
+    unsigned ktp[16];
+#pragma unroll
+    for (int tt = 0; tt < 32; ++tt) {
+      const int t = half * 32 + tt;
+      const float* l = lrs + t * 16; float z = bg;
+#pragma unroll
+      for (int r = 0; r < 16; ++r) z += l[r] * wg[r];
+      const float gv = logsig16(z);
+      const float b = dir ? (TOTAL - run) : (run + gv);
+      run += gv;
+      const size_t tg = (size_t)c * 64 + t;
+      const float qv = bf2f(proj[tg * NPROJ + PQG + dd]), kv = bf2f(proj[tg * NPROJ + PKG + dd]);
+      const float qt = qv * __expf(b) * 0.08838834764831845f, kt = kv * __expf(-b);
+      gq[(blk * 64 + t) * 128 + d] = f2bf(qt);
+      const bf16_t kb = f2bf(kt);
+      gk[(blk * 64 + t) * 128 + d] = kb;
+      if (tt & 1) ktp[tt >> 1] |= ((unsigned)kb) << 16; else ktp[tt >> 1] = kb;
+    }
     bf16_t* kd = gkt + (blk * 128 + d) * 64 + half * 32;
-#pragma unroll 1
-    for (int q = 0; q < 4; ++q) {
-      unsigned kp[4];
-#pragma unroll
-      for (int t8 = 0; t8 < 8; ++t8) {
-        const int t = half * 32 + q * 8 + t8;
-        const float* l = lrs + t * 16; float z = bg;
-#pragma unroll
-        for (int r = 0; r < 16; ++r) z += l[r] * wg[r];
-        const float gv = logsig16(z);
-        const float b = dir ? (TOTAL - run) : (run + gv);
-        run += gv;
-        const size_t tg = (size_t)c * 64 + t;
-        const float qv = bf2f(proj[tg * NPROJ + 2048 + dd]), kv = bf2f(proj[tg * NPROJ + 2560 + dd]);
-        const float qt = qv * __expf(b) * 0.08838834764831845f, kt = kv * __expf(-b);
-        gq[(blk * 64 + t) * 128 + d] = f2bf(qt);
-        const bf16_t kb = f2bf(kt);
-        gk[(blk * 64 + t) * 128 + d] = kb;
-        if (t8 & 1) kp[t8 >> 1] |= ((unsigned)kb) << 16; else kp[t8 >> 1] = kb;
-      }
-      u32x4 v = {kp[0], kp[1], kp[2], kp[3]}; *(u32x4*)(kd + 8 * q) = v;
-    }
+#pragma unroll
+    for (int q = 0; q < 4; ++q) { u32x4 v = {ktp[4 * q], ktp[4 * q + 1], ktp[4 * q + 2], ktp[4 * q + 3]}; *(u32x4*)(kd + 8 * q) = v; }
     if (half == 0) ge[blk * 128 + d] = __expf(TOTAL);
   }
 }
@@ -410,22 +438,35 @@
 #pragma unroll
     for (int r = 0; r < 16; ++r) Sacc[t][r] = 0.f;
   __syncthreads();
+  auto blk_of = [&](int step) __attribute__((always_inline)) { return (size_t)((dir * 4 + head) * 256 + chunk0 + (dir ? nchunk - 1 - step : step)); };
+  bf16x8 qf[8], kf[8];
+  {
+    const size_t blk = blk_of(0);
+#pragma unroll
+    for (int s = 0; s < 8; ++s) { qf[s] = *(const bf16x8*)(gq + blk * 8192 + (wi * 32 + l31) * 128 + s * 16 + h * 8); kf[s] = *(const bf16x8*)(gk + blk * 8192 + (wd * 32 + l31) * 128 + s * 16 + h * 8); }
+  }
   for (int step = 0; step < nchunk; ++step) {
     const int cgk = chunk0 + (dir ? nchunk - 1 - step : step);
     const size_t blk = (size_t)((dir * 4 + head) * 256 + cgk);
-    const bf16_t* gq_c = gq + blk * 8192; const bf16_t* gk_c = gk + blk * 8192; const bf16_t* gkt_c = gkt + blk * 8192;
+    const size_t blkn = blk_of(step + 1 < nchunk ? step + 1 : step);
+    const bf16_t* gkt_c = gkt + blk * 8192;
     const bf16_t* vt_c = vgT + ((size_t)(head * 256 + cgk) * 256 + slice * 64) * 64;
     const float* e_c = ge + blk * 128;
-    bf16x8 qf[8], kf[8], vf[4];
-#pragma unroll
-    for (int s = 0; s < 8; ++s) { qf[s] = *(const bf16x8*)(gq_c + (wi * 32 + l31) * 128 + s * 16 + h * 8); kf[s] = *(const bf16x8*)(gk_c + (wd * 32 + l31) * 128 + s * 16 + h * 8); }
+    bf16x8 vf[4], ktf[2][4]; f32x4 ev[2][4];
 #pragma unroll
     for (int s = 0; s < 4; ++s) vf[s] = *(const bf16x8*)(vt_c + (wd * 32 + l31) * 64 + s * 16 + h * 8);
+#pragma unroll
+    for (int t = 0; t < 2; ++t)
+#pragma unroll
+      for (int s = 0; s < 4; ++s) ktf[t][s] = *(const bf16x8*)(gkt_c + ((2 * wi + t) * 32 + l31) * 64 + s * 16 + h * 8);
     f32x16 X;
 #pragma unroll
     for (int r = 0; r < 16; ++r) X[r] = 0.f;
 #pragma unroll
     for (int s = 0; s < 8; ++s) X = MFMA32(kf[s], qf[s], X);
+    __builtin_amdgcn_sched_barrier(0);
+#pragma unroll
+    for (int s = 0; s < 8; ++s) kf[s] = *(const bf16x8*)(gk + blkn * 8192 + (wd * 32 + l31) * 128 + s * 16 + h * 8);
     {
       const int gi_ = wi * 32 + l31;
 #pragma unroll
@@ -442,7 +483,14 @@
     for (int r = 0; r < 16; ++r) o[r] = 0.f;
 #pragma unroll
     for (int s = 0; s < 8; ++s) { const bf16x8 sf = *(const bf16x8*)(St + (wd * 32 + l31) * 136 + s * 16 + h * 8); o = MFMA32(qf[s], sf, o); }
-    __syncthreads();
+    __builtin_amdgcn_sched_barrier(0);
+#pragma unroll
+    for (int s = 0; s < 8; ++s) qf[s] = *(const bf16x8*)(gq + blkn * 8192 + (wi * 32 + l31) * 128 + s * 16 + h * 8);
+    lds_barrier();
+#pragma unroll
+    for (int t = 0; t < 2; ++t)
+#pragma unroll
+      for (int q4 = 0; q4 < 4; ++q4) ev[t][q4] = *(const f32x4*)(e_c + (2 * wi + t) * 32 + 8 * q4 + 4 * h);
 #pragma unroll
     for (int s = 0; s < 4; ++s) { const bf16x8 af = *(const bf16x8*)(Am + (wi * 32 + l31) * 72 + s * 16 + h * 8); o = MFMA32(af, vf[s], o); }
     {
@@ -452,15 +500,14 @@
     }
 #pragma unroll
     for (int t = 0; t < 2; ++t) {
-      const int dkb = 2 * wi + t;
-#pragma unroll
-      for (int s = 0; s < 4; ++s) { const bf16x8 ktf = *(const bf16x8*)(gkt_c + (dkb * 32 + l31) * 64 + s * 16 + h * 8); Sacc[t] = MFMA32(ktf, vf[s], Sacc[t]); }
-#pragma unroll
-      for (int q4 = 0; q4 < 4; ++q4) { const f32x4 ev = *(const f32x4*)(e_c + dkb * 32 + 8 * q4 + 4 * h);
-#pragma unroll
-        for (int e = 0; e < 4; ++e) Sacc[t][4 * q4 + e] *= ev[e]; }
-    }
-    __syncthreads();
+#pragma unroll
+      for (int s = 0; s < 4; ++s) Sacc[t] = MFMA32(ktf[t][s], vf[s], Sacc[t]);
+#pragma unroll
+      for (int q4 = 0; q4 < 4; ++q4)
+#pragma unroll
+        for (int e = 0; e < 4; ++e) Sacc[t][4 * q4 + e] *= ev[t][q4][e];
+    }
+    lds_barrier();
 #pragma unroll
     for (int t = 0; t < 2; ++t) {
       const int dkb = 2 * wi + t;
@@ -470,7 +517,7 @@
         *(u32x2*)(St + (wd * 32 + l31) * 136 + dkb * 32 + 8 * q4 + 4 * h) = w;
       }
     }
-    __syncthreads();
+    lds_barrier();
   }
 }
 
@@ -481,106 +528,135 @@
   return b + (rel > 0 ? 16 : 0);
 }
 
-DI void attn_item(const Params& p, int g, int seq, int hd, int qt, int m, char* smem) {
+DI void attn_item(const Params& p, int g, int seq, int hd, int qt, int m, char* smem, int split_j, int sub) {
   const GroupInfo gi = group_info(p, g);
   const int S = gi.S;
   const int sb = seq * S, q0 = qt * 128;
   bf16_t* Ks = (bf16_t*)smem;
-  bf16_t* Vs = Ks + 2 * 32 * 72;
-  float* tab = (float*)(Vs + 2 * 128 * 40);
+  bf16_t* Vs = Ks + 4 * 32 * 72;
+  float* tab = (float*)(Vs + 4 * 128 * 40);
   const bf16_t* proj = (const bf16_t*)(p.ws + OFF_PROJ); const bf16_t* vaT = (const bf16_t*)(p.ws + OFF_VAT); bf16_t* oa = (bf16_t*)(p.ws + (m ? OFF_OA2 : OFF_OA));
-  const int tid = TID(), lane = tid & 63, wave = tid >> 6, h_ = lane >> 5, l31_ = lane & 31;
+  const int tid = TID(), lane = tid & 63, wave = __builtin_amdgcn_readfirstlane(tid >> 6), h_ = lane >> 5, l31_ = lane & 31;
   __syncthreads();
   for (int i = tid; i < 257; i += 256) tab[i] = p.rel_bias[t5_bucket(i - 128) * 8 + hd] * LOG2E;
+  const float cneg = p.rel_bias[15 * 8 + hd] * LOG2E, cpos = p.rel_bias[31 * 8 + hd] * LOG2E;
   const bf16_t* qrow = proj + (size_t)(sb + q0 + wave * 32 + l31_) * NPROJ + hd * 128 + h_ * 8;
   const int kr0 = tid >> 3, kc = (tid & 7) * 8;
   const int vr0 = tid >> 2, vc = (tid & 3) * 8;
-  const bf16_t* vsrc = vaT + (size_t)(hd * 128 + vr0) * TOKG + sb + vc;
-  const int nsteps = S >> 5;
+  const bf16_t* vsrc = vaT + (size_t)(hd * 512 + (sb >> 5)) * 4096 + tid * 8;
+  const int npairs = (split_j < 0) ? (S >> 6) : (S >> 6) / SPLIT_SP;
+  const int tbase = (split_j < 0) ? 0 : split_j * npairs * 2;
   const int qw0 = q0 + wave * 32;
-  {
-    bf16x8 qf[4];
-#pragma unroll
-    for (int s = 0; s < 4; ++s) qf[s] = *(const bf16x8*)(qrow + m * 64 + s * 16);
-    f32x16 O[4];
+  bf16x8 qf[4];
+#pragma unroll
+  for (int s = 0; s < 4; ++s) qf[s] = *(const bf16x8*)(qrow + m * 64 + s * 16);
+  f32x16 O[4];
+#pragma unroll
+  for (int dt = 0; dt < 4; ++dt)
+#pragma unroll
+    for (int r = 0; r < 16; ++r) O[dt][r] = 0.f;
+  f32x2 ls2 = {0.f, 0.f};
+  int region = 0;
+  const bf16_t* ksrc = (const bf16_t*)(p.ws + OFF_KBLK) + (size_t)((hd * 2 + m) * 512 + (sb >> 5)) * 2048 + tid * 8;
+  u32x4 rkA, rvA0, rvA1, rkB, rvB0, rvB1;
+  auto load_tile = [&](int t, u32x4& k, u32x4& v0, u32x4& v1) __attribute__((always_inline)) {
+    k = *(const u32x4*)(ksrc + (size_t)(tbase + t) * 2048);
+    v0 = *(const u32x4*)(vsrc + (size_t)(tbase + t) * 4096); v1 = *(const u32x4*)(vsrc + (size_t)(tbase + t) * 4096 + 2048);
+  };
+  auto store_tile = [&](int buf, const u32x4& k, const u32x4& v0, const u32x4& v1) __attribute__((always_inline)) {
+    bf16_t* Kn = Ks + buf * 32 * 72; bf16_t* Vn = Vs + buf * 128 * 40;
+    *(u32x4*)(Kn + kr0 * 72 + kc) = k;
+    *(u32x4*)(Vn + vr0 * 40 + vc) = v0; *(u32x4*)(Vn + (vr0 + 64) * 40 + vc) = v1;
+  };
+  auto rescale = [&](float f) __attribute__((always_inline)) {
 #pragma unroll
     for (int dt = 0; dt < 4; ++dt)
 #pragma unroll
-      for (int r = 0; r < 16; ++r) O[dt][r] = 0.f;
-    float ls = 0.f;
-    const bf16_t* ksrc = proj + (size_t)(sb + kr0) * NPROJ + 1024 + hd * 128 + m * 64 + kc;
-    u32x4 rkA, rvA0, rvA1;
-    auto load_tile = [&](int t, u32x4& k, u32x4& v0, u32x4& v1) __attribute__((always_inline)) {
-      k = *(const u32x4*)(ksrc + (size_t)(t * 32) * NPROJ);
-      v0 = *(const u32x4*)(vsrc + t * 32); v1 = *(const u32x4*)(vsrc + t * 32 + (size_t)64 * TOKG);
-    };
-    auto store_tile = [&](int buf, const u32x4& k, const u32x4& v0, const u32x4& v1) __attribute__((always_inline)) {
-      bf16_t* Kn = Ks + buf * 32 * 72; bf16_t* Vn = Vs + buf * 128 * 40;
-      *(u32x4*)(Kn + kr0 * 72 + kc) = k;
-      *(u32x4*)(Vn + vr0 * 40 + vc) = v0; *(u32x4*)(Vn + (vr0 + 64) * 40 + vc) = v1;
-    };
-    auto compute = [&](int st, int buf) __attribute__((always_inline)) {
-      const int k0 = st * 32, h = h_, l31 = l31_;
-      const bf16_t* Kb = Ks + buf * 32 * 72; const bf16_t* Vb = Vs + buf * 128 * 40;
-      const int rmin = k0 - (qw0 + 31), rmax = k0 + 31 - qw0;
+      for (int r = 0; r < 16; ++r) O[dt][r] *= f;
+    ls2 *= f;
+  };
+  auto compute = [&](int st, int buf) __attribute__((always_inline)) {
+    const int k0 = (tbase + st) * 32, h = h_, l31 = l31_;
+    const bf16_t* Kb = Ks + buf * 32 * 72; const bf16_t* Vb = Vs + buf * 128 * 40;
+    const int rmin = k0 - (qw0 + 31), rmax = k0 + 31 - qw0;
+    const bool farL = rmax <= -128, farR = rmin >= 128;
+    if (!farL && region == 0) { rescale(__builtin_amdgcn_exp2f(cneg)); region = 1; }
+    if (farR && region == 1) { rescale(__builtin_amdgcn_exp2f(-cpos)); region = 2; }
+    bf16x8 kf[4], vf[2][4];
+#pragma unroll
+    for (int s = 0; s < 4; ++s) kf[s] = *(const bf16x8*)(Kb + l31 * 72 + s * 16 + h * 8);
+#pragma unroll
+    for (int s2 = 0; s2 < 2; ++s2)
+#pragma unroll
+      for (int dt = 0; dt < 4; ++dt) vf[s2][dt] = *(const bf16x8*)(Vb + (dt * 32 + l31) * 40 + s2 * 16 + h * 8);
+    __builtin_amdgcn_sched_barrier(0);
+    f32x16 X;
+#pragma unroll
+    for (int r = 0; r < 16; ++r) X[r] = 0.f;
+#pragma unroll
+    for (int s = 0; s < 4; ++s) X = MFMA32(kf[s], qf[s], X);
+    if (farL || farR) {
+#pragma unroll
+      for (int r = 0; r < 16; ++r) X[r] = __builtin_amdgcn_exp2f(X[r]);
+    } else {
       const int rel0 = k0 - (qw0 + l31) + 128;
-      f32x16 X;
-#pragma unroll
-      for (int r = 0; r < 16; ++r) X[r] = 0.f;
-#pragma unroll
-      for (int s = 0; s < 4; ++s) { const bf16x8 kf = *(const bf16x8*)(Kb + l31 * 72 + s * 16 + h * 8); X = MFMA32(kf, qf[s], X); }
-      if (rmin >= 128 || rmax <= -128) {
-        const float bc = (rmin >= 128) ? tab[256] : tab[0];
-#pragma unroll
-        for (int r = 0; r < 16; ++r) X[r] = __builtin_amdgcn_exp2f(X[r] + bc);
-      } else {
-#pragma unroll
-        for (int r = 0; r < 16; ++r) { int idx = rel0 + crow(r, h); idx = idx < 0 ? 0 : (idx > 256 ? 256 : idx); X[r] = __builtin_amdgcn_exp2f(X[r] + tab[idx]); }
-      }
-      float sum = 0.f;
-#pragma unroll
-      for (int r = 0; r < 16; ++r) sum += X[r];
-      ls += sum;
-      bf16x8 pf[2];
-#pragma unroll
-      for (int s2 = 0; s2 < 2; ++s2) {
-        u32x4 w; w.x = pk_bf16(X[8 * s2], X[8 * s2 + 1]); w.y = pk_bf16(X[8 * s2 + 2], X[8 * s2 + 3]); w.z = pk_bf16(X[8 * s2 + 4], X[8 * s2 + 5]); w.w = pk_bf16(X[8 * s2 + 6], X[8 * s2 + 7]);
-        pf[s2] = __builtin_bit_cast(bf16x8, w);
-      }
-#pragma unroll
-      for (int s2 = 0; s2 < 2; ++s2)
-#pragma unroll
-        for (int dt = 0; dt < 4; ++dt) {
-          const bf16x8 vf = *(const bf16x8*)(Vb + (dt * 32 + l31) * 40 + s2 * 16 + h * 8);
-          O[dt] = MFMA32(pf[s2], vf, O[dt]);
-        }
-    };
-    load_tile(0, rkA, rvA0, rvA1);
+#pragma unroll
+      for (int r = 0; r < 16; ++r) { int idx = rel0 + crow(r, h); idx = idx < 0 ? 0 : (idx > 256 ? 256 : idx); X[r] = __builtin_amdgcn_exp2f(X[r] + tab[idx]); }
+    }
+    bf16x8 pf[2];
+#pragma unroll
+    for (int s2 = 0; s2 < 2; ++s2) {
+      u32x4 w; w.x = pk_bf16(X[8 * s2], X[8 * s2 + 1]); w.y = pk_bf16(X[8 * s2 + 2], X[8 * s2 + 3]); w.z = pk_bf16(X[8 * s2 + 4], X[8 * s2 + 5]); w.w = pk_bf16(X[8 * s2 + 6], X[8 * s2 + 7]);
+      ls2 += (f32x2){X[8 * s2], X[8 * s2 + 1]}; ls2 += (f32x2){X[8 * s2 + 2], X[8 * s2 + 3]};
+      ls2 += (f32x2){X[8 * s2 + 4], X[8 * s2 + 5]}; ls2 += (f32x2){X[8 * s2 + 6], X[8 * s2 + 7]};
+      pf[s2] = __builtin_bit_cast(bf16x8, w);
+    }
+#pragma unroll
+    for (int s2 = 0; s2 < 2; ++s2)
+#pragma unroll
+      for (int dt = 0; dt < 4; ++dt) O[dt] = MFMA32(pf[s2], vf[s2][dt], O[dt]);
+  };
+  load_tile(0, rkA, rvA0, rvA1);
+  load_tile(1, rkB, rvB0, rvB1);
+  __syncthreads();
+  store_tile(0, rkA, rvA0, rvA1);
+  store_tile(1, rkB, rvB0, rvB1);
+  __syncthreads();
+  for (int it = 0; it < npairs; ++it) {
+    const int set = it & 1;
+    if (it + 1 < npairs) { load_tile(2 * it + 2, rkA, rvA0, rvA1); load_tile(2 * it + 3, rkB, rvB0, rvB1); }
+    compute(2 * it, 2 * set);
+    compute(2 * it + 1, 2 * set + 1);
+    if (it + 1 < npairs) { store_tile(2 * (set ^ 1), rkA, rvA0, rvA1); store_tile(2 * (set ^ 1) + 1, rkB, rvB0, rvB1); }
     __syncthreads();
-    store_tile(0, rkA, rvA0, rvA1);
-    load_tile(1, rkA, rvA0, rvA1);
-    __syncthreads();
-    for (int st = 0; st < nsteps; st += 2) {
-      compute(st, 0);
-      store_tile(1, rkA, rvA0, rvA1);
-      if (st + 2 < nsteps) load_tile(st + 2, rkA, rvA0, rvA1);
-      __syncthreads();
-      compute(st + 1, 1);
-      if (st + 2 < nsteps) store_tile(0, rkA, rvA0, rvA1);
-      if (st + 3 < nsteps) load_tile(st + 3, rkA, rvA0, rvA1);
-      __syncthreads();
-    }
-    ls = half_swap_sum(ls);
-    int h = h_, l31 = l31_; OPAQUE(h); OPAQUE(l31);
-    bf16_t* obase = oa + (size_t)(sb + q0 + wave * 32) * 1024 + hd * 128 + l31;
-    const float inv = 1.f / ls;
+  }
+  if (split_j >= 0) {
+    if (region == 0) rescale(__builtin_amdgcn_exp2f(cneg));
+    else if (region == 2) rescale(__builtin_amdgcn_exp2f(cpos));
+  }
+  float ls = ls2.x + ls2.y;
+  ls += __shfl_xor(ls, 32);
+  int h = h_, l31 = l31_; OPAQUE(h); OPAQUE(l31);
+  if (split_j >= 0) {
+    bf16_t* po = (bf16_t*)(p.ws + OFF_PO) + (size_t)sub * 16384 + (wave * 32) * 128 + l31;
+    float* pl = (float*)(p.ws + OFF_PL) + sub * 128 + wave * 32;
+    if (h == 0) pl[l31] = ls;
 #pragma unroll
     for (int r = 0; r < 16; ++r) {
-      const float a = __shfl(inv, crow(r, h));
-#pragma unroll
-      for (int dt = 0; dt < 4; ++dt) obase[crow(r, h) * 1024 + dt * 32] = f2bf(O[dt][r] * a);
+#pragma unroll
+      for (int dt = 0; dt < 4; ++dt) po[crow(r, h) * 128 + dt * 32] = f2bf(O[dt][r]);
       asm volatile("" ::: "memory");
     }
+    return;
+  }
+  bf16_t* obase = oa + (size_t)(sb + q0 + wave * 32) * 1024 + hd * 128 + l31;
+  const float inv = 1.f / ls;
+#pragma unroll
+  for (int r = 0; r < 16; ++r) {
+    const float a = __shfl(inv, crow(r, h));
+#pragma unroll
+    for (int dt = 0; dt < 4; ++dt) obase[crow(r, h) * 1024 + dt * 32] = f2bf(O[dt][r] * a);
+    asm volatile("" ::: "memory");
   }
 }
 
@@ -589,7 +665,9 @@
   const GroupInfo gi = group_info(p, g);
   const int x = bid & 7;
   int* ctr = (int*)(p.ws + OFF_MISC) + gc * 8 + x;
-  const int nscan_x = gi.nseq * 4, total = nscan_x + 256, nq = gi.S >> 7;
+  const int nsplit = (gi.nseq == 1) ? SPLIT_NS : 0;
+  const int nreg = 256 - nsplit;
+  const int nscan_x = gi.nseq * 4, total = nscan_x + nreg + nsplit * SPLIT_SP, nq = gi.S >> 7;
   for (;;) {
     __syncthreads();
     if (TID() == 0) *s_item = atomicAdd(ctr, 1);
@@ -597,7 +675,8 @@
     const int item = *s_item;
     if (item >= total) break;
     if (item < nscan_x) gla_scan_unit(p, g, x * nscan_x + item, smem);
-    else { const int ai = item - nscan_x, idx = ai >> 1; attn_item(p, g, idx / nq, x, idx % nq, ai & 1, smem); }
+    else if (item < nscan_x + nreg) { const int ai = item - nscan_x, idx = ai >> 1; attn_item(p, g, idx / nq, x, idx % nq, ai & 1, smem, -1, 0); }
+    else { const int sidx = item - nscan_x - nreg, ai = nreg + sidx / SPLIT_SP, idx = ai >> 1; attn_item(p, g, idx / nq, x, idx % nq, ai & 1, smem, sidx % SPLIT_SP, x * 64 + sidx); }
   }
 }
 
@@ -620,7 +699,7 @@
   for (int tok = bid * 4 + wave; tok < TOKG; tok += nb * 4) {
     const size_t base = (size_t)tok * 1024 + lane * 16;
     const u32x4 f0 = *(const u32x4*)(of + base), f1 = *(const u32x4*)(of + base + 8), b0 = *(const u32x4*)(ob + base), b1 = *(const u32x4*)(ob + base + 8);
-    const u32x4 g0 = *(const u32x4*)(proj + (size_t)tok * NPROJ + 3072 + lane * 16), g1 = *(const u32x4*)(proj + (size_t)tok * NPROJ + 3072 + lane * 16 + 8);
+    const u32x4 g0 = *(const u32x4*)(proj + (size_t)tok * NPROJ + POG + lane * 16), g1 = *(const u32x4*)(proj + (size_t)tok * NPROJ + POG + lane * 16 + 8);
     const u32x4 a0 = *(const u32x4*)(oa + base), a1 = *(const u32x4*)(oa + base + 8), c0 = *(const u32x4*)(oa2 + base), c1 = *(const u32x4*)(oa2 + base + 8);
     float v[16], w[16], t[8], og[16];
     unpack8(f0, t);
@@ -641,23 +720,49 @@
     unpack8(g1, t);
 #pragma unroll
     for (int e = 0; e < 8; ++e) og[8 + e] = t[e];
-    unpack8(a0, t);
-#pragma unroll
-    for (int e = 0; e < 8; ++e) w[e] = t[e];
-    unpack8(a1, t);
-#pragma unroll
-    for (int e = 0; e < 8; ++e) w[8 + e] = t[e];
-    unpack8(c0, t);
-#pragma unroll
-    for (int e = 0; e < 8; ++e) w[e] -= lam * t[e];
-    unpack8(c1, t);
-#pragma unroll
-    for (int e = 0; e < 8; ++e) w[8 + e] -= lam * t[e];
+    if (gi.nseq == 1 && tok >= (128 - SPLIT_NS / 2) * 128) {
+      const int x = lane >> 3, row = tok & 127, ai0 = (tok >> 7) * 2 - (256 - SPLIT_NS);
+      const bf16_t* po = (const bf16_t*)(p.ws + OFF_PO); const float* pl = (const float*)(p.ws + OFF_PL);
+#pragma unroll
+      for (int m = 0; m < 2; ++m) {
+        float acc[16], lsum = 0.f;
+#pragma unroll
+        for (int e = 0; e < 16; ++e) acc[e] = 0.f;
+#pragma unroll
+        for (int j = 0; j < SPLIT_SP; ++j) {
+          const int sub = x * 64 + (ai0 + m) * SPLIT_SP + j;
+          lsum += pl[sub * 128 + row];
+          const bf16_t* src = po + (size_t)sub * 16384 + row * 128 + (lane & 7) * 16;
+          unpack8(*(const u32x4*)src, t);
+#pragma unroll
+          for (int e = 0; e < 8; ++e) acc[e] += t[e];
+          unpack8(*(const u32x4*)(src + 8), t);
+#pragma unroll
+          for (int e = 0; e < 8; ++e) acc[8 + e] += t[e];
+        }
+        const float sc = (m == 0) ? (1.f / lsum) : (-lam / lsum);
+#pragma unroll
+        for (int e = 0; e < 16; ++e) { if (m == 0) w[e] = acc[e] * sc; else w[e] += acc[e] * sc; }
+      }
+    } else {
+      unpack8(a0, t);
+#pragma unroll
+      for (int e = 0; e < 8; ++e) w[e] = t[e];
+      unpack8(a1, t);
+#pragma unroll
+      for (int e = 0; e < 8; ++e) w[8 + e] = t[e];
+      unpack8(c0, t);
+#pragma unroll
+      for (int e = 0; e < 8; ++e) w[e] -= lam * t[e];
+      unpack8(c1, t);
+#pragma unroll
+      for (int e = 0; e < 8; ++e) w[8 + e] -= lam * t[e];
+    }
     float s1 = 0.f, s2 = 0.f;
 #pragma unroll
     for (int e = 0; e < 16; ++e) { s1 += v[e] * v[e]; s2 += w[e] * w[e]; }
-    s1 += xor_swz<1>(s1); s2 += xor_swz<1>(s2); s1 += xor_swz<2>(s1); s2 += xor_swz<2>(s2);
-    s1 += xor_swz<4>(s1); s2 += xor_swz<4>(s2); s1 += xor_swz<8>(s1);
+    s1 += __shfl_xor(s1, 1); s2 += __shfl_xor(s2, 1); s1 += __shfl_xor(s1, 2); s2 += __shfl_xor(s2, 2);
+    s1 += __shfl_xor(s1, 4); s2 += __shfl_xor(s2, 4); s1 += __shfl_xor(s1, 8);
     const float r1 = rsqrtf(s1 * (1.f / 256.f) + EPSN), r2 = rsqrtf(s2 * (1.f / 128.f) + EPSN);
     float o1[8], o2[8];
 #pragma unroll
@@ -674,12 +779,13 @@
   const bf16_t* OA = (const bf16_t*)(p.ws + OFF_OA); const bf16_t* OB = (const bf16_t*)(p.ws + OFF_H);
   const bf16_t* WA = (const bf16_t*)(p.ws + OFF_WA); const bf16_t* WB = (const bf16_t*)(p.ws + OFF_WB);
   const bf16_t* proj = (const bf16_t*)(p.ws + OFF_PROJ); bf16_t* mg = (bf16_t*)(p.ws + OFF_GQ);
+  const int lane = TID() & 63, wave = TID() >> 6, wm_ = wave >> 1, wn_ = wave & 1, h_ = lane >> 5, l31_ = lane & 31;
   TileSched ts(bid, nb, 8);
   int mt, nt;
   while (ts.next(mt, nt)) {
     f32x16 acc[2][2]; zero_acc(acc);
     gemm_tile<false>(OA + (size_t)mt * 128 * 1024, 1024, WA + (size_t)nt * 128 * 1024, 1024, 1024, acc, As, Bs);
-    const int t_ = TID(); int wm = t_ >> 7, wn = (t_ >> 6) & 1, h = (t_ >> 5) & 1, l31 = t_ & 31;
+    int wm = wm_, wn = wn_, h = h_, l31 = l31_; OPAQUE(wm); OPAQUE(wn); OPAQUE(h); OPAQUE(l31);
     const bf16_t* pt = proj + (size_t)mt * 128 * NPROJ; bf16_t* mgt = mg + (size_t)mt * 128 * 1024;
 #pragma unroll
     for (int mi = 0; mi < 2; ++mi)
@@ -688,9 +794,9 @@
 #pragma unroll
         for (int r = 0; r < 16; ++r) {
           const int off = (wm * 64 + mi * 32 + crow(r, h)) * NPROJ + nt * 128 + wn * 64 + ni * 32 + l31;
-          const float sga = bf2f(pt[off + 4096]), sgb = fmaxf(bf2f(pt[off + 5120]), 1e-20f);
+          const float sga = bf2f(pt[off + PGA]), sgb = fmaxf(bf2f(pt[off + PGB]), 1e-20f);
           acc[mi][ni][r] *= sga / sgb;
-          if ((r & 3) == 3) asm volatile("" ::: "memory");
+          if (r == 15) asm volatile("" ::: "memory");
         }
     gemm_tile<false>(OB + (size_t)mt * 128 * 1024, 1024, WB + (size_t)nt * 128 * 1024, 1024, 1024, acc, As, Bs);
     OPAQUE(wm); OPAQUE(wn); OPAQUE(h); OPAQUE(l31);
@@ -698,12 +804,16 @@
     for (int mi = 0; mi < 2; ++mi)
 #pragma unroll
       for (int ni = 0; ni < 2; ++ni)
+      {
+        bf16_t gb16[16];
+#pragma unroll
+        for (int r = 0; r < 16; ++r) gb16[r] = pt[(wm * 64 + mi * 32 + crow(r, h)) * NPROJ + nt * 128 + wn * 64 + ni * 32 + l31 + PGB];
 #pragma unroll
         for (int r = 0; r < 16; ++r) {
           const int rl = wm * 64 + mi * 32 + crow(r, h), cl = nt * 128 + wn * 64 + ni * 32 + l31;
-          mgt[rl * 1024 + cl] = f2bf(acc[mi][ni][r] * fmaxf(bf2f(pt[rl * NPROJ + cl + 5120]), 1e-20f));
-          if ((r & 3) == 3) asm volatile("" ::: "memory");
+          mgt[rl * 1024 + cl] = f2bf(acc[mi][ni][r] * fmaxf(bf2f(gb16[r]), 1e-20f));
         }
+      }
   }
 }
 
@@ -712,12 +822,13 @@
   bf16_t* As = (bf16_t*)smem; bf16_t* Bs = As + 128 * 72;
   const bf16_t* MG = (const bf16_t*)(p.ws + OFF_GQ); const bf16_t* WO = (const bf16_t*)(p.ws + OFF_WO);
   const float* mod = (const float*)(p.ws + OFF_MOD);
+  const int lane = TID() & 63, wave = TID() >> 6, wm_ = wave >> 1, wn_ = wave & 1, h_ = lane >> 5, l31_ = lane & 31;
   TileSched ts(bid, nb, 8);
   int mt, nt;
   while (ts.next(mt, nt)) {
     f32x16 acc[2][2]; zero_acc(acc);
     gemm_tile<false>(MG + (size_t)mt * 128 * 1024, 1024, WO + (size_t)nt * 128 * 1024, 1024, 1024, acc, As, Bs);
-    const int t_ = TID(); int wm = t_ >> 7, wn = (t_ >> 6) & 1, h = (t_ >> 5) & 1, l31 = t_ & 31;
+    int wm = wm_, wn = wn_, h = h_, l31 = l31_; OPAQUE(wm); OPAQUE(wn); OPAQUE(h); OPAQUE(l31);
     const int b = row_batch(gi, mt * 128);
     const float* xt = gi.x + (size_t)mt * 128 * 1024; float* ot = gi.out + (size_t)mt * 128 * 1024;
 #pragma unroll
@@ -726,12 +837,12 @@
       const float gt = mod[b * 6144 + 2048 + col];
 #pragma unroll
       for (int mi = 0; mi < 2; ++mi) {
-#pragma unroll
-        for (int r = 0; r < 16; ++r) {
-          const int off = (wm * 64 + mi * 32 + crow(r, h)) * 1024 + col;
-          ot[off] = xt[off] + gt * acc[mi][ni][r];
-        }
-        asm volatile("" ::: "memory");
+        float xv[16];
+#pragma unroll
+        for (int r = 0; r < 16; ++r) xv[r] = xt[(wm * 64 + mi * 32 + crow(r, h)) * 1024 + col];
+#pragma unroll
+        for (int r = 0; r < 16; ++r) ot[(wm * 64 + mi * 32 + crow(r, h)) * 1024 + col] = xv[r] + gt * acc[mi][ni][r];
+
       }
     }
   }
@@ -740,12 +851,13 @@
 DI void phase_up(const Params& p, int g, char* smem, int bid, int nb) {
   bf16_t* As = (bf16_t*)smem; bf16_t* Bs = As + 128 * 72;
   const bf16_t* H2 = (const bf16_t*)(p.ws + OFF_H); const bf16_t* WU = (const bf16_t*)(p.ws + OFF_WUP); bf16_t* U = (bf16_t*)(p.ws + OFF_PROJ);
+  const int lane = TID() & 63, wave = TID() >> 6, wm_ = wave >> 1, wn_ = wave & 1, h_ = lane >> 5, l31_ = lane & 31;
   TileSched ts(bid, nb, 32);
   int mt, nt;
   while (ts.next(mt, nt)) {
     f32x16 acc[2][2]; zero_acc(acc);
     gemm_tile<false>(H2 + (size_t)mt * 128 * 1024, 1024, WU + (size_t)nt * 128 * 1024, 1024, 1024, acc, As, Bs);
-    const int t_ = TID(); int wm = t_ >> 7, wn = (t_ >> 6) & 1, h = (t_ >> 5) & 1, l31 = t_ & 31;
+    int wm = wm_, wn = wn_, h = h_, l31 = l31_; OPAQUE(wm); OPAQUE(wn); OPAQUE(h); OPAQUE(l31);
 #pragma unroll
     for (int mi = 0; mi < 2; ++mi)
 #pragma unroll
@@ -763,12 +875,13 @@
   bf16_t* As = (bf16_t*)smem; bf16_t* Bs = As + 128 * 72;
   const bf16_t* U = (const bf16_t*)(p.ws + OFF_PROJ); const bf16_t* WD = (const bf16_t*)(p.ws + OFF_WDN);
   const float* mod = (const float*)(p.ws + OFF_MOD);
+  const int lane = TID() & 63, wave = TID() >> 6, wm_ = wave >> 1, wn_ = wave & 1, h_ = lane >> 5, l31_ = lane & 31;
   TileSched ts(bid, nb, 8);
   int mt, nt;
   while (ts.next(mt, nt)) {
     f32x16 acc[2][2]; zero_acc(acc);
     gemm_tile<false>(U + (size_t)mt * 128 * 4096, 4096, WD + (size_t)nt * 128 * 4096, 4096, 4096, acc, As, Bs);
-    const int t_ = TID(); int wm = t_ >> 7, wn = (t_ >> 6) & 1, h = (t_ >> 5) & 1, l31 = t_ & 31;
+    int wm = wm_, wn = wn_, h = h_, l31 = l31_; OPAQUE(wm); OPAQUE(wn); OPAQUE(h); OPAQUE(l31);
     const int b = row_batch(gi, mt * 128);
     float* ot = gi.out + (size_t)mt * 128 * 1024;
 #pragma unroll
@@ -777,12 +890,12 @@
       const float gt = mod[b * 6144 + 5120 + col];
 #pragma unroll
       for (int mi = 0; mi < 2; ++mi) {
-#pragma unroll
-        for (int r = 0; r < 16; ++r) {
-          const int off = (wm * 64 + mi * 32 + crow(r, h)) * 1024 + col;
-          ot[off] += gt * acc[mi][ni][r];
-        }
-        asm volatile("" ::: "memory");
+        float xv[16];
+#pragma unroll
+        for (int r = 0; r < 16; ++r) xv[r] = ot[(wm * 64 + mi * 32 + crow(r, h)) * 1024 + col];
+#pragma unroll
+        for (int r = 0; r < 16; ++r) ot[(wm * 64 + mi * 32 + crow(r, h)) * 1024 + col] = xv[r] + gt * acc[mi][ni][r];
+
       }
     }
   }
@@ -806,7 +919,7 @@
 struct XcdBarrier { unsigned* bar; unsigned x; volatile LAS unsigned* st; };
 DI XcdBarrier xcd_barrier_post(unsigned* bar, volatile LAS unsigned* st) {
   XcdBarrier b; b.bar = bar; b.x = xb_xcc_id(); b.st = st;
-  if (TID() == 0) (void)xb_add(&bar[XB_XCNT(b.x)], 1u);
+  if (threadIdx.x == 0) (void)xb_add(&bar[XB_XCNT(b.x)], 1u);
   return b;
 }
 DI void xcd_barrier_complete(unsigned* bar, unsigned x, unsigned& nloc, unsigned& nx) {
@@ -825,7 +938,7 @@
 DI void xcd_barrier(const XcdBarrier& b) {
   asm volatile("s_waitcnt vmcnt(0)" ::: "memory");
   __syncthreads();
-  if (TID() == 0) {
+  if (threadIdx.x == 0) {
     unsigned* bar = b.bar;
     __builtin_amdgcn_s_waitcnt(0);
     unsigned nloc = b.st[0], nx = b.st[1];
@@ -851,7 +964,7 @@
   __syncthreads();
 }
 
-constexpr int SMEM_BYTES = 17 * 512 * 4 + 4 * 17 * 64 * 4;
+constexpr int SMEM_BYTES = 4 * 128 * 72 * 2;
 
 DI void run_phase(const Params& p, int ph, int g, char* smem, int* s_item, int bid, int nb) {
   switch (ph) {
@@ -871,22 +984,20 @@
 }
 
 template <int PH>
-__global__ void __launch_bounds__(256, 3) k_phase(Params p, int g) {
-  __shared__ __attribute__((aligned(16))) char smem[SMEM_BYTES];
+__global__ void __launch_bounds__(256, 2) k_phase(Params p, int g) {
+  extern __shared__ __attribute__((aligned(16))) char smem[];
   __shared__ int s_item;
-  TID_init();
   run_phase(p, PH, g, smem, &s_item, blockIdx.x, gridDim.x);
 }
-template <int PH> static void launch_phase(const Params& p, int g, hipStream_t stream) { k_phase<PH><<<512, 256, 0, stream>>>(p, g); }
+template <int PH> static void launch_phase(const Params& p, int g, hipStream_t stream) { (void)hipFuncSetAttribute((const void*)k_phase<PH>, hipFuncAttributeMaxDynamicSharedMemorySize, SMEM_BYTES); k_phase<PH><<<512, 256, SMEM_BYTES, stream>>>(p, g); }
 
 #if ONE_LAUNCH
-__global__ void __launch_bounds__(256, 3) k_mega(Params p) {
-  __shared__ __attribute__((aligned(16))) char smem[SMEM_BYTES];
+__global__ void __launch_bounds__(256, 2) k_mega(Params p) {
+  extern __shared__ __attribute__((aligned(16))) char smem[];
   __shared__ int s_item;
   __shared__ uint4 xb_words;
   cg::grid_group grid = cg::this_grid();
   const int bid = blockIdx.x, nb = gridDim.x;
-  TID_init();
   if (threadIdx.x == 0) xb_words = make_uint4(0u, 0u, 0u, 0u);
   __syncthreads();
   (void)xcd_barrier_post((unsigned*)(p.ws + OFF_BAR), (volatile LAS unsigned*)&xb_words);
@@ -902,6 +1013,7 @@
 #pragma unroll 1
     for (int ph = (g == 0 ? 1 : 2); ph <= 10; ++ph) {
       run_phase(p, ph, g, smem, &s_item, bid, nb);
+      if (ph == p.probe_mode) { seam(); run_phase(p, ph, g, smem, &s_item, bid, nb); }
       if (ph == 10 && g < 2) run_phase(p, 1, g + 1, smem, &s_item, bid, nb);
       if (!(g == 2 && ph == 10)) seam();
     }
@@ -915,6 +1027,7 @@
   for (int i = 0; i < 27; ++i) pp[i] = (const float*)d_in[i];
   p.out = (float*)d_out;
   p.ws = (char*)d_ws;
+  p.probe_mode = PROBE_MODE; p.pad_ = 0;
   if (ws_size < WS_TOTAL) { fprintf(stderr, "workspace too small: %zu < %zu\n", ws_size, (size_t)WS_TOTAL); return; }
 #if ONE_LAUNCH
   static int grid_blocks = 0;
@@ -922,13 +1035,14 @@
     int dev = 0, cus = 0, per_cu = 0;
     hipGetDevice(&dev);
     hipDeviceGetAttribute(&cus, hipDeviceAttributeMultiprocessorCount, dev);
-    hipOccupancyMaxActiveBlocksPerMultiprocessor(&per_cu, k_mega, 256, 0);
-    if (per_cu > 3) per_cu = 3;
+    (void)hipFuncSetAttribute((const void*)k_mega, hipFuncAttributeMaxDynamicSharedMemorySize, SMEM_BYTES);
+    hipOccupancyMaxActiveBlocksPerMultiprocessor(&per_cu, k_mega, 256, SMEM_BYTES);
+    if (per_cu > 2) per_cu = 2;
     grid_blocks = cus * per_cu;
   }
   hipMemsetAsync((char*)d_ws + OFF_MISC, 0, 32768, stream);
   void* args[] = {&p};
-  hipError_t e = hipLaunchCooperativeKernel((void*)k_mega, dim3(grid_blocks), dim3(256), args, 0, stream);
+  hipError_t e = hipLaunchCooperativeKernel((void*)k_mega, dim3(grid_blocks), dim3(256), args, SMEM_BYTES, stream);
   if (e != hipSuccess) fprintf(stderr, "cooperative launch failed: %s (grid %d)\n", hipGetErrorString(e), grid_blocks);
 #else
   hipMemsetAsync((char*)d_ws + OFF_MISC, 0, 32768, stream);
```

Result: faster. 7.182 ms (-5.2%).
